# Performance work log

Hardware: AMD Instinct MI355X
Metric: run time of the kernel (lower is better)

Reference implementation:

```python
"""YOCO-style hybrid decoder trunk: gated DeltaNet layers, then differential-attention layers sharing one K/V.

Layers [0, DEPTH//2) use gated DeltaNet linear attention (chunked). Each has a combined q/k/v/z/beta/alpha
projection, a causal depthwise conv on q/k/v, L2-normalised q/k, per-head decay and a gated per-head RMSNorm.
The residual stream after the last DeltaNet layer (including its MLP) is projected once to a shared K/V.
Layers [DEPTH//2, DEPTH) use causal NoPE differential attention on that K/V, each with its own query
projection, lambda and sub-LN. Every layer ends with a squared-ReLU MLP. Each sub-layer is post-normalised:
x <- LayerNorm(alpha*x + f(x)).

Input x: (BATCH, SEQ, D_MODEL) float32. Output: (BATCH, SEQ, D_MODEL).
"""
import math
import jax, jax.numpy as jnp
from jax import lax

D_MODEL = 2048
BATCH = 8
SEQ = 4096
DEPTH = 4

N_A_LAYERS = DEPTH // 2
N_B_LAYERS = DEPTH - N_A_LAYERS
GDN_HEADS = 16
GDN_DK = 128
GDN_DV = 128
GDN_QK_WIDTH = GDN_HEADS * GDN_DK
GDN_V_WIDTH = GDN_HEADS * GDN_DV
GDN_CONV_CH = 2 * GDN_QK_WIDTH + GDN_V_WIDTH
GDN_PROJ = GDN_CONV_CH + GDN_V_WIDTH + 2 * GDN_HEADS
CONV_WIDTH = 4
CHUNK = 64
GDN_EPS = 1e-6
DIFF_HEADS = 16
DIFF_DK = D_MODEL // DIFF_HEADS // 2
DIFF_DV = 2 * DIFF_DK
DIFF_Q_WIDTH = 2 * DIFF_HEADS * DIFF_DK
DIFF_V_WIDTH = DIFF_HEADS * DIFF_DV
Q_BLOCK = 128
SUBLN_EPS = 1e-5
D_FF = 4 * D_MODEL
ALPHA = (2 * DEPTH) ** 0.25
BETA = (8 * DEPTH) ** -0.25
LN_EPS = 1e-5


def layer_norm(x, g, b):
    xf = x.astype(jnp.float32)
    mu = jnp.mean(xf, axis=-1, keepdims=True)
    var = jnp.mean(jnp.square(xf - mu), axis=-1, keepdims=True)
    return ((xf - mu) * lax.rsqrt(var + LN_EPS) * g + b).astype(x.dtype)


def rms_norm(x, w, eps):
    xf = x.astype(jnp.float32)
    return (xf * lax.rsqrt(jnp.mean(jnp.square(xf), axis=-1, keepdims=True) + eps) * w).astype(x.dtype)


def l2_normalize(x):
    xf = x.astype(jnp.float32)
    return xf * lax.rsqrt(jnp.sum(jnp.square(xf), axis=-1, keepdims=True) + GDN_EPS)


def causal_conv_silu(u, w):
    S = u.shape[1]
    K = w.shape[0]
    up = jnp.pad(u, ((0, 0), (K - 1, 0), (0, 0)))
    y = up[:, 0:S] * w[0]
    for j in range(1, K):
        y = y + up[:, j:j + S] * w[j]
    return jax.nn.silu(y)


def gated_delta_rule_chunked(q, k, v, g, beta):
    """q,k: [B,H,S,dk] (unit-norm k, scaled q); v: [B,H,S,dv]; g (log decay), beta: [B,H,S].
    Recurrence S_t = exp(g_t) S_{t-1} (I - beta_t k_t k_t^T) + beta_t k_t v_t^T, o_t = S_t^T q_t."""
    B, H, S, dk = q.shape
    dv = v.shape[-1]
    N = S // CHUNK
    q = q.reshape(B, H, N, CHUNK, dk)
    k = k.reshape(B, H, N, CHUNK, dk)
    v = v.reshape(B, H, N, CHUNK, dv)
    beta = beta.reshape(B, H, N, CHUNK)
    g = jnp.cumsum(g.reshape(B, H, N, CHUNK), axis=-1)
    causal = jnp.tril(jnp.ones((CHUNK, CHUNK), dtype=bool))
    strict = jnp.tril(jnp.ones((CHUNK, CHUNK), dtype=bool), k=-1)
    decay = jnp.exp(jnp.where(causal, g[..., :, None] - g[..., None, :], -jnp.inf))
    k_beta = k * beta[..., None]
    lower = jnp.where(strict, jnp.einsum('bhnid,bhnjd->bhnij', k_beta, k) * decay, 0.0)
    tri = lower + jnp.eye(CHUNK, dtype=lower.dtype)
    rhs = jnp.concatenate([v * beta[..., None], k_beta * jnp.exp(g)[..., None]], axis=-1)
    sol = lax.linalg.triangular_solve(tri, rhs, left_side=True, lower=True, unit_diagonal=True)
    u, w = sol[..., :dv], sol[..., dv:]
    attn_intra = jnp.einsum('bhnid,bhnjd->bhnij', q, k) * decay

    def step(state, inp):
        q_n, k_n, u_n, w_n, g_n, a_n = inp
        v_new = u_n - jnp.einsum('bhck,bhkv->bhcv', w_n, state)
        o = (jnp.einsum('bhck,bhkv->bhcv', q_n * jnp.exp(g_n)[..., None], state)
             + jnp.einsum('bhij,bhjv->bhiv', a_n, v_new))
        g_last = g_n[..., -1]
        state = (state * jnp.exp(g_last)[..., None, None]
                 + jnp.einsum('bhck,bhcv->bhkv', k_n * jnp.exp(g_last[..., None] - g_n)[..., None], v_new))
        return state, o

    to_front = lambda t: jnp.moveaxis(t, 2, 0)
    xs = (to_front(q), to_front(k), to_front(u), to_front(w), to_front(g), to_front(attn_intra))
    state0 = jnp.zeros((B, H, dk, dv), jnp.float32)
    _, o = lax.scan(step, state0, xs)
    return jnp.moveaxis(o, 0, 2).reshape(B, H, S, dv)


def gated_deltanet(x, w_in, conv_w, a_log, dt_bias, norm_w, w_out):
    B, S, _ = x.shape
    p = x @ w_in
    qkv = causal_conv_silu(p[..., :GDN_CONV_CH], conv_w)
    z = p[..., GDN_CONV_CH:GDN_CONV_CH + GDN_V_WIDTH]
    b = p[..., GDN_CONV_CH + GDN_V_WIDTH:GDN_CONV_CH + GDN_V_WIDTH + GDN_HEADS]
    a = p[..., GDN_CONV_CH + GDN_V_WIDTH + GDN_HEADS:]
    q = l2_normalize(qkv[..., :GDN_QK_WIDTH].reshape(B, S, GDN_HEADS, GDN_DK)) * (GDN_DK ** -0.5)
    k = l2_normalize(qkv[..., GDN_QK_WIDTH:2 * GDN_QK_WIDTH].reshape(B, S, GDN_HEADS, GDN_DK))
    v = qkv[..., 2 * GDN_QK_WIDTH:].reshape(B, S, GDN_HEADS, GDN_DV).astype(jnp.float32)
    beta = jax.nn.sigmoid(b.astype(jnp.float32))
    g = -jnp.exp(a_log.astype(jnp.float32)) * jax.nn.softplus(a.astype(jnp.float32) + dt_bias.astype(jnp.float32))
    tr = lambda t: jnp.swapaxes(t, 1, 2)
    o = gated_delta_rule_chunked(tr(q), tr(k), tr(v), tr(g), tr(beta))
    o = jnp.swapaxes(o, 1, 2).astype(x.dtype)
    o = rms_norm(o, norm_w, GDN_EPS) * jax.nn.silu(z.reshape(B, S, GDN_HEADS, GDN_DV))
    return o.reshape(B, S, GDN_V_WIDTH) @ w_out


def shared_kv(x, w_kv):
    B, S, _ = x.shape
    kv = x @ w_kv
    k = kv[..., :DIFF_Q_WIDTH].reshape(B, S, DIFF_HEADS, 2, DIFF_DK).transpose(0, 2, 3, 1, 4)
    v = kv[..., DIFF_Q_WIDTH:].reshape(B, S, DIFF_HEADS, DIFF_DV).transpose(0, 2, 1, 3)
    return k, v


def diff_attention(x, w_q, lam_params, subln_w, w_o, k_sh, v_sh, lambda_init):
    B, S, _ = x.shape
    nb = S // Q_BLOCK
    q = (x @ w_q).reshape(B, S, DIFF_HEADS, 2, DIFF_DK).transpose(0, 2, 3, 1, 4)
    qb = q.reshape(B, DIFF_HEADS, 2, nb, Q_BLOCK, DIFF_DK).transpose(3, 0, 1, 2, 4, 5)
    lp = lam_params.astype(jnp.float32)
    lam = jnp.exp(jnp.sum(lp[0] * lp[1])) - jnp.exp(jnp.sum(lp[2] * lp[3])) + lambda_init
    k_pos = jnp.arange(S)
    scale = DIFF_DK ** -0.5

    def block(args):
        q_i, i = args
        s = jnp.einsum('bhcqd,bhckd->bhcqk', q_i, k_sh).astype(jnp.float32) * scale
        q_pos = i * Q_BLOCK + jnp.arange(Q_BLOCK)
        s = jnp.where(k_pos[None, :] <= q_pos[:, None], s, -jnp.inf)
        p = jax.nn.softmax(s, axis=-1)
        attn = p[:, :, 0] - lam * p[:, :, 1]
        return jnp.einsum('bhqk,bhkv->bhqv', attn.astype(v_sh.dtype), v_sh)

    o = lax.map(block, (qb, jnp.arange(nb)))
    o = o.transpose(1, 2, 0, 3, 4).reshape(B, DIFF_HEADS, S, DIFF_DV)
    o = rms_norm(o, subln_w, SUBLN_EPS) * (1.0 - lambda_init)
    return o.transpose(0, 2, 1, 3).reshape(B, S, DIFF_V_WIDTH) @ w_o


def sq_relu_mlp(x, w_up, w_down):
    return jnp.square(jax.nn.relu(x @ w_up)) @ w_down


def setup_inputs(seed: int = 0) -> dict:
    key = jax.random.key(seed)
    ks = jax.random.split(key, 16)
    nrm = lambda k, shape, scale: jax.random.normal(k, shape, jnp.float32) * scale
    x = nrm(ks[0], (BATCH, SEQ, D_MODEL), 1.0)
    gdn_w_in = nrm(ks[1], (N_A_LAYERS, D_MODEL, GDN_PROJ), D_MODEL ** -0.5)
    gdn_conv_w = nrm(ks[2], (N_A_LAYERS, CONV_WIDTH, GDN_CONV_CH), CONV_WIDTH ** -0.5)
    gdn_a_log = jnp.log(jax.random.uniform(ks[3], (N_A_LAYERS, GDN_HEADS), jnp.float32, 1.0, 16.0))
    dt = jnp.exp(jax.random.uniform(ks[4], (N_A_LAYERS, GDN_HEADS), jnp.float32, math.log(1e-3), math.log(1e-1)))
    gdn_dt_bias = dt + jnp.log(-jnp.expm1(-dt))
    gdn_norm_w = 1.0 + nrm(ks[5], (N_A_LAYERS, GDN_DV), 0.02)
    gdn_w_out = nrm(ks[6], (N_A_LAYERS, GDN_V_WIDTH, D_MODEL), GDN_V_WIDTH ** -0.5 * BETA)
    diff_w_q = nrm(ks[7], (N_B_LAYERS, D_MODEL, DIFF_Q_WIDTH), D_MODEL ** -0.5)
    diff_lambda = nrm(ks[8], (N_B_LAYERS, 4, DIFF_DK), 0.1)
    diff_subln_w = 1.0 + nrm(ks[9], (N_B_LAYERS, DIFF_DV), 0.02)
    diff_w_o = nrm(ks[10], (N_B_LAYERS, DIFF_V_WIDTH, D_MODEL), DIFF_V_WIDTH ** -0.5 * BETA)
    shared_w_kv = nrm(ks[11], (D_MODEL, DIFF_Q_WIDTH + DIFF_V_WIDTH), D_MODEL ** -0.5)
    mlp_w_up = nrm(ks[12], (DEPTH, D_MODEL, D_FF), D_MODEL ** -0.5)
    mlp_w_down = nrm(ks[13], (DEPTH, D_FF, D_MODEL), D_FF ** -0.5 * BETA)
    ln_g = 1.0 + nrm(ks[14], (DEPTH, 2, D_MODEL), 0.02)
    ln_b = nrm(ks[15], (DEPTH, 2, D_MODEL), 0.02)
    return {"x": x, "gdn_w_in": gdn_w_in, "gdn_conv_w": gdn_conv_w, "gdn_a_log": gdn_a_log,
            "gdn_dt_bias": gdn_dt_bias, "gdn_norm_w": gdn_norm_w, "gdn_w_out": gdn_w_out,
            "diff_w_q": diff_w_q, "diff_lambda": diff_lambda, "diff_subln_w": diff_subln_w,
            "diff_w_o": diff_w_o, "shared_w_kv": shared_w_kv, "mlp_w_up": mlp_w_up,
            "mlp_w_down": mlp_w_down, "ln_g": ln_g, "ln_b": ln_b}


def reference(x, gdn_w_in, gdn_conv_w, gdn_a_log, gdn_dt_bias, gdn_norm_w, gdn_w_out,
              diff_w_q, diff_lambda, diff_subln_w, diff_w_o, shared_w_kv, mlp_w_up,
              mlp_w_down, ln_g, ln_b):
    k_sh = None
    v_sh = None
    for l in range(DEPTH):
        if l < N_A_LAYERS:
            h = gated_deltanet(x, gdn_w_in[l], gdn_conv_w[l], gdn_a_log[l], gdn_dt_bias[l],
                               gdn_norm_w[l], gdn_w_out[l])
        else:
            j = l - N_A_LAYERS
            lambda_init = 0.8 - 0.6 * math.exp(-0.3 * l)
            h = diff_attention(x, diff_w_q[j], diff_lambda[j], diff_subln_w[j], diff_w_o[j],
                               k_sh, v_sh, lambda_init)
        x = layer_norm(ALPHA * x + h, ln_g[l, 0], ln_b[l, 0])
        x = layer_norm(ALPHA * x + sq_relu_mlp(x, mlp_w_up[l], mlp_w_down[l]), ln_g[l, 1], ln_b[l, 1])
        if l == N_A_LAYERS - 1:
            k_sh, v_sh = shared_kv(x, shared_w_kv)
    return x
```

## Files before the change

kernel.hip:

```cpp
#include <hip/hip_runtime.h>
#include <hip/hip_bf16.h>
#include <cstdio>
#include <cstdint>
#include <cmath>

namespace pg8 {
#define PG8_LAS __attribute__((address_space(3)))
typedef unsigned short bf16_t;
typedef short bf16x8 __attribute__((ext_vector_type(8)));
typedef float f32x4 __attribute__((ext_vector_type(4)));
typedef unsigned u32x4 __attribute__((ext_vector_type(4)));
constexpr int BM = 256, BK = 64, HALF = 128, HTB = HALF * BK * 2  , STAGE_BYTES = 8 * HTB, NXCD = 8, WGM = 8;

__host__ __device__ __forceinline__ int lds_byte(int r, int c) { const int st = (r >> 4) * 2 + (c >> 5), rr = r & 15, cc = c & 31, ob = rr * 64 + cc * 2; return st * 1024 + (ob ^ (((ob >> 9) & 1) << 5)); }
__host__ __device__ __forceinline__ void stage_rc(int b, int& R, int& C) { const int st = b / 1024, sb = b % 1024, swz = sb ^ (((sb >> 9) & 1) << 5); R = (st >> 1) * 16 + swz / 64; C = (st & 1) * 32 + (swz % 64) / 2; }
__host__ __device__ __forceinline__ int perm32(int rho) { const int n = rho >> 4, i = rho & 15; return 8 * (i >> 2) + 4 * n + (i & 3); }

struct Unit { int pm, pn; };
struct Gemm { const bf16_t* A; const bf16_t* Bt; int M, N, K, lda; };

struct StaticOrder {
    int nM, nN, nwg, G, c;
    __host__ __device__ void init(int M, int N, int G_, int c_) { nM = M / BM; nN = N / BM; nwg = nM * nN; G = G_; c = c_; }
    __host__ __device__ bool next(int i, Unit& u) const {
        const long L = (long)i * G + c; if (L >= nwg) return false;
        int wgid = (int)L; { const int q = nwg / NXCD, r = nwg % NXCD, xcd = wgid % NXCD, off = wgid / NXCD; wgid = (xcd < r ? xcd * (q + 1) : r * (q + 1) + (xcd - r) * q) + off; }
        const int nig = WGM * nN, gid = wgid / nig, fm = gid * WGM, gsz = (nM - fm) < WGM ? (nM - fm) : WGM;
        u.pm = fm + ((wgid % nig) % gsz); u.pn = (wgid % nig) / gsz; return true;
    }
    __device__ __forceinline__ void a_ready(const Unit&) const {}
    __device__ __forceinline__ void done(const Unit&) const {}
};

__device__ __forceinline__ unsigned cvt_pk_bf16(float lo, float hi) { unsigned r; asm volatile("v_cvt_pk_bf16_f32 %0, %1, %2" : "=v"(r) : "v"(lo), "v"(hi)); return r; }

template <int ACT> struct EpiStore {
    static constexpr bool PERM = true, AFTER_DRAIN = false;
    bf16_t* O; int ldc; int split_cols; size_t split_stride; int scale_tile; float scale0; bf16_t* halo;
    __device__ __forceinline__ void operator()(const f32x4 (&acc)[2][2][4][2], const Unit& u, int wr, int wc, int fr, int fq) const {
        const int row0 = u.pm * BM + wr * 64 + fr; int colt = u.pn * BM; bf16_t* base = O;
        int t = 0; if (split_cols) { t = colt / split_cols; base += (size_t)t * split_stride; colt -= t * split_cols; }
        const float sc = (t == scale_tile) ? scale0 : 1.f;
        const int col0 = colt + wc * 32 + 8 * fq;
#pragma unroll
        for (int ai = 0; ai < 2; ++ai)
#pragma unroll
            for (int m = 0; m < 4; ++m) { const int row = row0 + ai * HALF + m * 16; bf16_t* rowp = base + (size_t)row * ldc + col0;
#pragma unroll
                for (int bj = 0; bj < 2; ++bj) { f32x4 v0 = acc[ai][bj][m][0], v1 = acc[ai][bj][m][1];
                    if (ACT == 1) {
#pragma unroll
                        for (int e = 0; e < 4; ++e) { const float a = fmaxf(v0[e], 0.f), b = fmaxf(v1[e], 0.f); v0[e] = a * a; v1[e] = b * b; } }
                    v0 = v0 * sc; v1 = v1 * sc; u32x4 w; w.x = cvt_pk_bf16(v0[0], v0[1]); w.y = cvt_pk_bf16(v0[2], v0[3]); w.z = cvt_pk_bf16(v1[0], v1[1]); w.w = cvt_pk_bf16(v1[2], v1[3]);
                    if (O != nullptr) *(u32x4*)(rowp + bj * HALF) = w; else asm volatile("" :: "v"(w));
                    if (halo != nullptr && m == 3 && fr >= 13) { const int c = col0 + bj * HALF; if (c < 6144) *(u32x4*)(halo + ((size_t)(row >> 6) * 3 + (fr - 13)) * 6144 + c) = w; }
                } }
    }
};
struct EpiResid {
    static constexpr bool PERM = false, AFTER_DRAIN = false;
    const float* yin; float* yout; const float* mu; const float* rstd; const float* g; const float* b; int ldc; float alpha;
    __device__ __forceinline__ void operator()(const f32x4 (&acc)[2][2][4][2], const Unit& u, int wr, int wc, int fr, int fq) const {
        const int row0 = u.pm * BM + wr * 64 + fr; const int col0 = u.pn * BM + wc * 32 + 4 * fq;
#pragma unroll
        for (int ai = 0; ai < 2; ++ai)
#pragma unroll
            for (int m = 0; m < 4; ++m) { const int row = row0 + ai * HALF + m * 16; const float mr = mu[row], rs = rstd[row]; const size_t off = (size_t)row * ldc + col0;
#pragma unroll
                for (int bj = 0; bj < 2; ++bj)
#pragma unroll
                    for (int n = 0; n < 2; ++n) { const f32x4 yv = *(const f32x4*)(yin + off + bj * HALF + n * 16);
                        const f32x4 gv = *(const f32x4*)(g + col0 + bj * HALF + n * 16), bv = *(const f32x4*)(b + col0 + bj * HALF + n * 16);
                        const f32x4 xv = ((yv - mr) * rs) * gv + bv;
                        *(f32x4*)(yout + off + bj * HALF + n * 16) = xv * alpha + acc[ai][bj][m][n]; }
                if (m & 1) asm volatile("" ::: "memory"); }
    }
};

template <class Epi, class Sched, bool ALIGN_EPI = false, bool SP2 = false>
__device__ __forceinline__ void gemm_phase(PG8_LAS unsigned char* lds, const Gemm g, const Sched& S, const Epi& E) {
    int tid_ = threadIdx.x; asm volatile("" : "+v"(tid_));
    const int tid = tid_, wid = __builtin_amdgcn_readfirstlane(tid >> 6), lane = tid & 63, wr = wid >> 2, wc = wid & 3, fr = lane & 15, fq = lane >> 4;
    const int K = g.K, nt = K / BK, lda = g.lda;
    unsigned voffA[2], voffB[2];
#pragma unroll
    for (int i = 0; i < 2; ++i) { int R, C; stage_rc(tid * 16 + i * 8192, R, C); const int Rb = Epi::PERM ? ((R & ~31) + perm32(R & 31)) : R;
        voffA[i] = (unsigned)(R * lda + C) * 2u; voffB[i] = (unsigned)(Rb * K + C) * 2u; }
    const size_t kstep = (size_t)(BK * 2);
    const size_t hA = (size_t)HALF * lda * 2, hB = (size_t)HALF * K * 2;
    const size_t tA = 2 * hA, tB = 2 * hB;
    const unsigned ldsw = (unsigned)wid * 1024u;
    const int aoff = lds_byte(wr * 64 + fr, fq * 8), boff = lds_byte(wc * 32 + fr, fq * 8);
#define PG8_SA(b, h) (((b) * 2 + (h)) * HTB)
#define PG8_SB(b, h) ((4 + (b) * 2 + (h)) * HTB)
#define PG8_STAGE(bufoff, gbase, voff) do { _Pragma("unroll") for (int _i = 0; _i < 2; ++_i) \
        __builtin_amdgcn_global_load_lds((const unsigned*)((const char*)(gbase) + (voff)[_i]), (PG8_LAS unsigned*)(lds + (bufoff) + ldsw + _i * 8192), 16, 0, 0); } while (0)
#define PG8_LDA(dst, b, h) do { _Pragma("unroll") for (int m = 0; m < 4; ++m) _Pragma("unroll") for (int k = 0; k < 2; ++k) dst[m][k] = *(const PG8_LAS bf16x8*)(lds + PG8_SA(b, h) + aoff + m * 2048 + k * 1024); } while (0)
#define PG8_LDB(dst, b, h) do { _Pragma("unroll") for (int n = 0; n < 2; ++n) _Pragma("unroll") for (int k = 0; k < 2; ++k) dst[n][k] = *(const PG8_LAS bf16x8*)(lds + PG8_SB(b, h) + boff + n * 2048 + k * 1024); } while (0)
#define PG8_MMA(ai, bj, At, Bt) do { __builtin_amdgcn_s_setprio(1); _Pragma("unroll") for (int m = 0; m < 4; ++m) _Pragma("unroll") for (int n = 0; n < 2; ++n) _Pragma("unroll") for (int k = 0; k < 2; ++k) \
        acc[ai][bj][m][n] = __builtin_amdgcn_mfma_f32_16x16x32_bf16(Bt[n][k], At[m][k], acc[ai][bj][m][n], 0, 0, 0); __builtin_amdgcn_s_setprio(0); } while (0)
#define PG8_WAIT_V(n) asm volatile("s_waitcnt vmcnt(" #n ")" ::: "memory")
#define PG8_WAIT_L(n) asm volatile("s_waitcnt lgkmcnt(" #n ")" ::: "memory")
#define PG8_BAR __builtin_amdgcn_s_barrier()
#define PG8_SCHED __builtin_amdgcn_sched_barrier(0)
    Unit cur, nxt; int ui = 0;
    if (!S.next(0, cur)) return;
    f32x4 acc[2][2][4][2];
#pragma unroll
    for (int a = 0; a < 2; ++a)
#pragma unroll
        for (int b = 0; b < 2; ++b)
#pragma unroll
            for (int m = 0; m < 4; ++m)
#pragma unroll
                for (int n = 0; n < 2; ++n) acc[a][b][m][n] = (f32x4){0.f, 0.f, 0.f, 0.f};
    bf16x8 At[4][2], B0[2][2], B1[2][2];
    const char* cA = (const char*)g.A + (size_t)cur.pm * tA; const char* cB = (const char*)g.Bt + (size_t)cur.pn * tB;
    S.a_ready(cur);
    if constexpr (SP2) {
        PG8_STAGE(PG8_SB(0, 0), cB, voffB); PG8_STAGE(PG8_SB(0, 1), cB + hB, voffB); PG8_STAGE(PG8_SA(0, 0), cA, voffA); PG8_STAGE(PG8_SA(0, 1), cA + hA, voffA);
        if (wr == 1) PG8_BAR;
        PG8_WAIT_V(2); PG8_BAR;
        PG8_STAGE(PG8_SB(1, 0), cB + kstep, voffB); PG8_STAGE(PG8_SA(1, 0), cA + kstep, voffA); PG8_STAGE(PG8_SB(1, 1), cB + hB + kstep, voffB);
        PG8_WAIT_V(6); PG8_BAR;
    } else {
        PG8_STAGE(PG8_SB(0, 0), cB, voffB); PG8_STAGE(PG8_SA(0, 0), cA, voffA); PG8_STAGE(PG8_SB(0, 1), cB + hB, voffB); PG8_STAGE(PG8_SA(0, 1), cA + hA, voffA);
        if (wr == 1) PG8_BAR;
        PG8_WAIT_V(4); PG8_BAR;
        PG8_STAGE(PG8_SB(1, 0), cB + kstep, voffB); PG8_STAGE(PG8_SA(1, 0), cA + kstep, voffA); PG8_STAGE(PG8_SB(1, 1), cB + hB + kstep, voffB);
        PG8_WAIT_V(6); PG8_BAR;
    }
    for (;;) {
        const bool has_next = S.next(ui + 1, nxt);
        const char* nA = has_next ? (const char*)g.A + (size_t)nxt.pm * tA : cA; const char* nB = has_next ? (const char*)g.Bt + (size_t)nxt.pn * tB : cB;
        for (int t = 0; t < nt; t += 2) {
            const bool last = (t == nt - 2);
            const char* a1 = cA + (size_t)(t + 1) * kstep;
            const char* a2 = last ? nA : cA + (size_t)(t + 2) * kstep; const char* b2 = last ? nB : cB + (size_t)(t + 2) * kstep;
            const char* a3 = a2 + kstep; const char* b3 = b2 + kstep;
            if (last && has_next) S.a_ready(nxt);
            if constexpr (SP2) {
            PG8_LDB(B0, 0, 0); PG8_LDB(B1, 0, 1); PG8_SCHED; PG8_LDA(At, 0, 0); PG8_STAGE(PG8_SA(1, 1), a1 + hA, voffA);
            PG8_WAIT_V(8); PG8_WAIT_L(0); PG8_BAR; PG8_MMA(0, 0, At, B0); PG8_MMA(0, 1, At, B1); PG8_BAR; PG8_SCHED;
            PG8_LDA(At, 0, 1); PG8_STAGE(PG8_SB(0, 0), b2, voffB); PG8_STAGE(PG8_SB(0, 1), b2 + hB, voffB); PG8_STAGE(PG8_SA(0, 0), a2, voffA);
            PG8_WAIT_V(8); PG8_WAIT_L(0); PG8_BAR; PG8_MMA(1, 0, At, B0); PG8_MMA(1, 1, At, B1); PG8_BAR; PG8_SCHED;
            PG8_LDB(B0, 1, 0); PG8_LDB(B1, 1, 1); PG8_SCHED; PG8_LDA(At, 1, 0); PG8_STAGE(PG8_SA(0, 1), a2 + hA, voffA);
            PG8_WAIT_V(8); PG8_WAIT_L(0); PG8_BAR; PG8_MMA(0, 0, At, B0); PG8_MMA(0, 1, At, B1); PG8_BAR; PG8_SCHED;
            PG8_LDA(At, 1, 1); PG8_STAGE(PG8_SB(1, 0), b3, voffB); PG8_STAGE(PG8_SB(1, 1), b3 + hB, voffB); PG8_STAGE(PG8_SA(1, 0), a3, voffA);
            PG8_WAIT_V(8); PG8_WAIT_L(0); PG8_BAR; PG8_MMA(1, 0, At, B0); PG8_MMA(1, 1, At, B1); PG8_BAR; PG8_SCHED;
            } else {
            PG8_LDB(B0, 0, 0); PG8_SCHED; PG8_LDA(At, 0, 0); PG8_STAGE(PG8_SA(1, 1), a1 + hA, voffA);
            PG8_WAIT_L(8); PG8_BAR; PG8_WAIT_L(0); PG8_MMA(0, 0, At, B0); PG8_BAR; PG8_SCHED;
            PG8_LDB(B1, 0, 1); PG8_STAGE(PG8_SB(0, 0), b2, voffB);
            PG8_BAR; PG8_WAIT_L(0); PG8_MMA(0, 1, At, B1); PG8_BAR;
            PG8_LDA(At, 0, 1); PG8_STAGE(PG8_SA(0, 0), a2, voffA);
            PG8_BAR; PG8_WAIT_L(0); PG8_MMA(1, 0, At, B0); PG8_BAR; PG8_SCHED;
            PG8_STAGE(PG8_SB(0, 1), b2 + hB, voffB);
            PG8_WAIT_V(6); PG8_BAR; PG8_MMA(1, 1, At, B1); PG8_BAR;
            PG8_LDB(B0, 1, 0); PG8_SCHED; PG8_LDA(At, 1, 0); PG8_STAGE(PG8_SA(0, 1), a2 + hA, voffA);
            PG8_WAIT_L(8); PG8_BAR; PG8_WAIT_L(0); PG8_MMA(0, 0, At, B0); PG8_BAR; PG8_SCHED;
            PG8_LDB(B1, 1, 1); PG8_STAGE(PG8_SB(1, 0), b3, voffB);
            PG8_BAR; PG8_WAIT_L(0); PG8_MMA(0, 1, At, B1); PG8_BAR;
            PG8_LDA(At, 1, 1); PG8_STAGE(PG8_SA(1, 0), a3, voffA);
            PG8_BAR; PG8_WAIT_L(0); PG8_MMA(1, 0, At, B0); PG8_BAR; PG8_SCHED;
            PG8_STAGE(PG8_SB(1, 1), b3 + hB, voffB);
            PG8_WAIT_V(6); PG8_BAR; PG8_MMA(1, 1, At, B1); PG8_BAR;
            }
        }
        if constexpr (ALIGN_EPI) { if (wr == 0) PG8_BAR; }
        if constexpr (!Epi::AFTER_DRAIN) { E(acc, cur, wr, wc, fr, fq); S.done(cur); }
        if (!has_next) break;
#pragma unroll
        for (int a = 0; a < 2; ++a)
#pragma unroll
            for (int b = 0; b < 2; ++b)
#pragma unroll
                for (int m = 0; m < 4; ++m)
#pragma unroll
                    for (int n = 0; n < 2; ++n) acc[a][b][m][n] = (f32x4){0.f, 0.f, 0.f, 0.f};
        cur = nxt; cA = nA; cB = nB; ++ui;
        if constexpr (ALIGN_EPI) { if (wr == 1) PG8_BAR; }
    }
    PG8_WAIT_V(0);
    if constexpr (!ALIGN_EPI) { if (wr == 0) PG8_BAR; }
    PG8_BAR;
#undef PG8_SA
#undef PG8_SB
#undef PG8_STAGE
#undef PG8_LDA
#undef PG8_LDB
#undef PG8_MMA
#undef PG8_WAIT_V
#undef PG8_WAIT_L
#undef PG8_BAR
#undef PG8_SCHED
}
}
#include <hip/hip_bf16.h>
namespace attn_body {
using bf16=__hip_bfloat16;
using bf16x8=__attribute__((ext_vector_type(8)))short;
using s16x4=__attribute__((ext_vector_type(4)))short;
using f32x16=__attribute__((ext_vector_type(16)))float;
using u32x4=__attribute__((ext_vector_type(4)))unsigned;
constexpr int BATCH=8,SEQ=4096,D=64,DM=2048;
constexpr int NW=8,QBLK=32,QB=QBLK*NW,KVBLK=64,NQB=SEQ/QB;
constexpr int ATTN_PITCH=DM, ATTN_UNIT_ROWS=QB;
__device__ __forceinline__ int crow(int r,int hi){return (r&3)+8*(r>>2)+4*hi;}
#define SBAR() __builtin_amdgcn_sched_barrier(0)
__device__ __forceinline__ void cmask(f32x16&p0,f32x16&p1,int jb,int qrel,int hi){
  const float NEG=-INFINITY; int kb=64*jb+4*hi;
  #pragma unroll
  for(int r=0;r<16;++r){int kv=kb+(r&3)+8*(r>>2); if(kv>qrel)p0[r]=NEG; if(kv+32>qrel)p1[r]=NEG;}
}

constexpr int NSLOT=3, SLOTB=8192;
constexpr int LDS_K=0, LDS_V=NSLOT*SLOTB, LDS_WS=2*NSLOT*SLOTB, LDS_OST=LDS_WS+NW*64*4, LDS_BYTES=LDS_OST+NW*4096;
constexpr float C2=0.125f*1.4426950408889634f;
__device__ __forceinline__ void glds16(const void*gsrc,unsigned lds_dst){unsigned keep;
  asm volatile("s_mov_b32 %0, m0\n\ts_mov_b32 m0, %2\n\ts_nop 0\n\tglobal_load_lds_dwordx4 %1, off\n\ts_mov_b32 m0, %0":"=&s"(keep):"v"(gsrc),"s"(lds_dst):"memory");}
__device__ __forceinline__ float max3f(float a,float b,float c){float r;asm("v_max3_f32 %0, %1, %2, %3":"=v"(r):"v"(a),"v"(b),"v"(c));return r;}
__device__ __forceinline__ float max2f(float a,float b){float r;asm("v_max_f32_e32 %0, %1, %2":"=v"(r):"v"(a),"v"(b));return r;}
__device__ __forceinline__ float fadd_s(float a,float b){float r;asm("v_add_f32_e32 %0, %1, %2":"=v"(r):"v"(a),"v"(b));return r;}
__device__ __forceinline__ float fsub_s(float a,float b){float r;asm("v_sub_f32_e32 %0, %1, %2":"=v"(r):"v"(a),"v"(b));return r;}
typedef float f32x2_t __attribute__((ext_vector_type(2))); typedef __bf16 bf16x2_t __attribute__((ext_vector_type(2)));
__device__ __forceinline__ unsigned cvtpk_s(float lo,float hi){f32x2_t v={lo,hi};bf16x2_t b=__builtin_convertvector(v,bf16x2_t);return __builtin_bit_cast(unsigned,b);}
#define WAIT_BAR(N) asm volatile("s_waitcnt vmcnt(" #N ") lgkmcnt(0)\n\ts_barrier":::"memory")

__device__ __forceinline__ void qkt(f32x16&p0,f32x16&p1,const char*Kslot,const bf16x8*qr,const f32x16&negm,int r32,int hi){
  const char*kb=Kslot+hi*1024+r32*16;
  #pragma unroll
  for(int d0=0;d0<4;++d0){
    const bf16x8 b0=*reinterpret_cast<const bf16x8*>(kb+d0*2048);
    const bf16x8 b1=*reinterpret_cast<const bf16x8*>(kb+d0*2048+512);
    if(d0==0){p0=__builtin_amdgcn_mfma_f32_32x32x16_bf16(b0,qr[0],negm,0,0,0);p1=__builtin_amdgcn_mfma_f32_32x32x16_bf16(b1,qr[0],negm,0,0,0);}
    else{p0=__builtin_amdgcn_mfma_f32_32x32x16_bf16(b0,qr[d0],p0,0,0,0);p1=__builtin_amdgcn_mfma_f32_32x32x16_bf16(b1,qr[d0],p1,0,0,0);}}
}
typedef __attribute__((address_space(3))) const char* lds_cptr;
typedef short v4i16_t __attribute__((ext_vector_type(4)));
__device__ __forceinline__ void kload8(bf16x8*kf,lds_cptr kp){
  kf[0]=*(const __attribute__((address_space(3))) bf16x8*)(kp);      kf[1]=*(const __attribute__((address_space(3))) bf16x8*)(kp+512);
  kf[2]=*(const __attribute__((address_space(3))) bf16x8*)(kp+2048); kf[3]=*(const __attribute__((address_space(3))) bf16x8*)(kp+2560);
  kf[4]=*(const __attribute__((address_space(3))) bf16x8*)(kp+4096); kf[5]=*(const __attribute__((address_space(3))) bf16x8*)(kp+4608);
  kf[6]=*(const __attribute__((address_space(3))) bf16x8*)(kp+6144); kf[7]=*(const __attribute__((address_space(3))) bf16x8*)(kp+6656);
}
__device__ __forceinline__ void kload2(bf16x8*kf,lds_cptr kp,int j){ kf[2*j]=*(const __attribute__((address_space(3))) bf16x8*)(kp+j*2048); kf[2*j+1]=*(const __attribute__((address_space(3))) bf16x8*)(kp+j*2048+512); }
__device__ __forceinline__ s16x4 vtr(lds_cptr p){ return __builtin_bit_cast(s16x4,__builtin_amdgcn_ds_read_tr16_b64_v4i16((__attribute__((address_space(3))) v4i16_t*)p)); }
__device__ __forceinline__ float rowmax(const f32x16&p0,const f32x16&p1){
  float a=max3f(p0[0],p0[1],p1[0]),b=max3f(p0[2],p0[3],p1[1]);a=max3f(a,p1[2],p1[3]);
  #pragma unroll
  for(int r=4;r<16;r+=4){a=max3f(a,p0[r],p0[r+1]);b=max3f(b,p0[r+2],p0[r+3]);a=max3f(a,p1[r],p1[r+1]);b=max3f(b,p1[r+2],p1[r+3]);}
  const float m=max2f(a,b);
  auto rr=__builtin_amdgcn_permlane32_swap(__float_as_uint(m),__float_as_uint(m),false,false);
  return max2f(__uint_as_float(rr[0]),__uint_as_float(rr[1]));
}
__device__ __forceinline__ void pv(f32x16*o,int vb,bf16x8 pa0,bf16x8 pa1,bf16x8 pa2,bf16x8 pa3){
  #pragma unroll
  for(int d0=0;d0<2;++d0){s16x4 lo[4],hi[4];
    #pragma unroll
    for(int ks=0;ks<4;++ks){
      asm volatile("ds_read_b64_tr_b16 %0,%1 offset:%c2":"=&v"(lo[ks]):"v"(vb),"i"(d0*4096+ks*1024):"memory");
      asm volatile("ds_read_b64_tr_b16 %0,%1 offset:%c2":"=&v"(hi[ks]):"v"(vb),"i"(d0*4096+ks*1024+512):"memory");}
    asm volatile("s_waitcnt lgkmcnt(0)":::"memory");SBAR();
    #define PK(k) (bf16x8){lo[k][0],lo[k][1],lo[k][2],lo[k][3],hi[k][0],hi[k][1],hi[k][2],hi[k][3]}
    o[d0]=__builtin_amdgcn_mfma_f32_32x32x16_bf16(pa0,PK(0),o[d0],0,0,0);
    o[d0]=__builtin_amdgcn_mfma_f32_32x32x16_bf16(pa1,PK(1),o[d0],0,0,0);
    o[d0]=__builtin_amdgcn_mfma_f32_32x32x16_bf16(pa2,PK(2),o[d0],0,0,0);
    o[d0]=__builtin_amdgcn_mfma_f32_32x32x16_bf16(pa3,PK(3),o[d0],0,0,0);
    #undef PK
  }
}

#ifndef ATTN_STORE16
#define ATTN_STORE16(p,v) (*(u32x4*)(p)=(v))
#endif
template<int THRL> __device__ __forceinline__ void attn_unit(int b,int qkcol,int vcol,int ocol,int qb,const bf16*Q,const bf16*__restrict__ K,const bf16*__restrict__ V,bf16*O,char*shm){
  int tid_=threadIdx.x; asm volatile("":"+v"(tid_));
  const int tid=tid_,lane=tid&63,r32=lane&31,hi=lane>>5; const int wid=__builtin_amdgcn_readfirstlane(tid>>6);
  const long rowbase=(long)b*SEQ; const int q0=qb*QB;
  const bf16*Qw=Q+(rowbase+q0+wid*QBLK)*DM+qkcol;
  const bf16*Kh=K+rowbase*DM+qkcol,*Vh=V+rowbase*DM+vcol;
  const unsigned lds0=(unsigned)(uintptr_t)shm;
  float*wsf=(float*)(shm+LDS_WS)+wid*64;
  const bf16*ksrc=Kh+(long)lane*DM+wid*8;
  const bf16*vsrc=Vh+(long)(16*(wid&3)+(lane>>2))*DM+(wid>>2)*32+(lane&3)*8;
  const unsigned kdst=lds0+LDS_K+wid*1024, vdst=lds0+LDS_V+wid*1024;
  #define DMA_K(t,slot) glds16(ksrc+(long)(t)*KVBLK*DM,(unsigned)__builtin_amdgcn_readfirstlane(kdst+(slot)))
  #define DMA_V(t,slot) glds16(vsrc+(long)(t)*KVBLK*DM,(unsigned)__builtin_amdgcn_readfirstlane(vdst+(slot)))
  const int vb0=(int)(lds0+LDS_V)+((lane>>4)&1)*32+(lane&3)*8+(4*hi+((lane&15)>>2))*64;
  const char*Kbase=shm+LDS_K; bf16x8 kf[8];
  const lds_cptr shm3=(lds_cptr)shm; const lds_cptr kp0=shm3+LDS_K+hi*1024+r32*16; const lds_cptr vp0=shm3+LDS_V+((lane>>4)&1)*32+(lane&3)*8+(4*hi+((lane&15)>>2))*64;
  const int NT=(q0+QB)/KVBLK;
  DMA_K(0,0);DMA_V(0,0);DMA_K(1,SLOTB);
  bf16x8 qr[4];
  #pragma unroll
  for(int d0=0;d0<4;++d0)qr[d0]=*reinterpret_cast<const bf16x8*>(&Qw[(long)r32*DM+d0*16+hi*8]);
  float mhat=0.f,l_reg=0.f;f32x16 o[2];o[0]=f32x16{};o[1]=f32x16{};f32x16 negm=f32x16{};asm volatile("":"+v"(negm));
  const int qrel=wid*QBLK+r32;
  #define CMASK(P0,P1,t) do{int jb_=(t)-(NT-4); if(jb_>=0)cmask(P0,P1,jb_,qrel,hi);}while(0)
  bool resc=false;
  #define START(P0,P1) do{ const float rm=rowmax(P0,P1); resc=false; \
    { const float dl=rm; mhat=fadd_s(mhat,dl); \
      _Pragma("unroll") for(int r=0;r<16;++r){P0[r]=fsub_s(P0[r],dl);P1[r]=fsub_s(P1[r],dl);} \
      _Pragma("unroll") for(int r=0;r<16;++r)negm[r]=-mhat; asm volatile("":"+v"(negm)); } \
    _Pragma("unroll") for(int r=0;r<16;++r)P0[r]=__builtin_amdgcn_exp2f(P0[r]); }while(0)
  #define RESC() do{ if(resc){ asm volatile("s_waitcnt lgkmcnt(0)":::"memory"); \
      _Pragma("unroll") for(int d_=0;d_<2;++d_) _Pragma("unroll") for(int r=0;r<16;++r)o[d_][r]*=wsf[crow(r,hi)]; } }while(0)
  f32x16 pA0,pA1,pB0,pB1;
  int sl_prev=0,sl_cur=0,sl_next=SLOTB;
  #define ROT() do{sl_prev=sl_cur;sl_cur=sl_next;sl_next=(sl_next==(NSLOT-1)*SLOTB)?0:sl_next+SLOTB;}while(0)
  DMA_K(2,2*SLOTB);
  WAIT_BAR(3);
  qkt(pA0,pA1,Kbase,qr,negm,r32,hi);asm volatile("s_nop 15\n\ts_nop 7":"+v"(pA0),"+v"(pA1));CMASK(pA0,pA1,0);
  START(pA0,pA1);
  _Pragma("unroll") for(int r=0;r<16;++r)pA1[r]=__builtin_amdgcn_exp2f(pA1[r]);
  WAIT_BAR(0);
  DMA_K(3,0);DMA_V(1,SLOTB);
  ROT();
  kload8(kf,kp0+sl_cur);
  WAIT_BAR(2);
  s16x4 vlo[8],vhi[8]; u32x4 pw0,pw1,pw2,pw3;
  #define PKW(P,B) cvtpk_s(P[B],P[B+1])
  #define PAF(k) __builtin_bit_cast(bf16x8,pw##k)
  #define VFR(i) (bf16x8){vlo[i][0],vlo[i][1],vlo[i][2],vlo[i][3],vhi[i][0],vhi[i][1],vhi[i][2],vhi[i][3]}
  #define PIN(x) asm volatile("":"+v"(x))
  #define MX3(a,b,c) __builtin_fmaxf(__builtin_fmaxf((a),(b)),(c))
  #define GAPA(MF,A0,A1,A2,A3,W0,W1,PW) do{ MF; sacc+=A0; sacc+=A1; sacc+=A2; sacc+=A3; PIN(sacc); W0; W1; PIN(PW); SBAR(); }while(0)
  #define EX(v) __builtin_amdgcn_exp2f(v)
  #define GAPB(MF,X,B) do{ MF; X[B]=EX(X[B]); X[B+1]=EX(X[B+1]); X[B+2]=EX(X[B+2]); X[B+3]=EX(X[B+3]); PIN(X); SBAR(); }while(0)
  #define VRD(i) do{ vlo[i]=vtr(vp_+(((i)>>2)*4096+((i)&3)*1024)); vhi[i]=vtr(vp_+(((i)>>2)*4096+((i)&3)*1024+512)); }while(0)
  #define KRD(G,j) do{ if(G){ kload2(kf,kp0+sl_next,j); SBAR(); } }while(0)
  #define STEP(C0,C1,P0,P1,t,GK,GV,GL) do{ SBAR(); \
    const lds_cptr vp_=vp0+sl_prev; \
    VRD(0); SBAR(); float sacc=(P0[0]+P0[1]); \
    GAPA(C0=__builtin_amdgcn_mfma_f32_32x32x16_bf16(kf[0],qr[0],negm,0,0,0), P0[2],P0[3],P0[4],P0[5],     pw0[0]=PKW(P0,0), pw0[1]=PKW(P0,2), pw0); \
    VRD(4); SBAR(); GAPA(C1=__builtin_amdgcn_mfma_f32_32x32x16_bf16(kf[1],qr[0],negm,0,0,0), P0[6],P0[7],P0[8],P0[9],     pw0[2]=PKW(P0,4), pw0[3]=PKW(P0,6), pw0); \
    VRD(1); SBAR(); GAPA(C0=__builtin_amdgcn_mfma_f32_32x32x16_bf16(kf[2],qr[1],C0,0,0,0),   P0[10],P0[11],P0[12],P0[13], pw1[0]=PKW(P0,8), pw1[1]=PKW(P0,10), pw1); \
    VRD(5); SBAR(); GAPA(C1=__builtin_amdgcn_mfma_f32_32x32x16_bf16(kf[3],qr[1],C1,0,0,0),   P0[14],P0[15],P1[0],P1[1],   pw1[2]=PKW(P0,12),pw1[3]=PKW(P0,14), pw1); \
    VRD(2); SBAR(); GAPA(C0=__builtin_amdgcn_mfma_f32_32x32x16_bf16(kf[4],qr[2],C0,0,0,0),   P1[2],P1[3],P1[4],P1[5],     pw2[0]=PKW(P1,0), pw2[1]=PKW(P1,2), pw2); \
    VRD(6); SBAR(); GAPA(C1=__builtin_amdgcn_mfma_f32_32x32x16_bf16(kf[5],qr[2],C1,0,0,0),   P1[6],P1[7],P1[8],P1[9],     pw2[2]=PKW(P1,4), pw2[3]=PKW(P1,6), pw2); \
    VRD(3); SBAR(); GAPA(C0=__builtin_amdgcn_mfma_f32_32x32x16_bf16(kf[6],qr[3],C0,0,0,0),   P1[10],P1[11],P1[12],P1[13], pw3[0]=PKW(P1,8), pw3[1]=PKW(P1,10), pw3); \
    VRD(7); SBAR(); GAPA(C1=__builtin_amdgcn_mfma_f32_32x32x16_bf16(kf[7],qr[3],C1,0,0,0),   P1[14],P1[15],0.f,0.f,       pw3[2]=PKW(P1,12),pw3[3]=PKW(P1,14), pw3); \
    l_reg+=sacc; \
    if(GK){DMA_K((t)+3,sl_cur);} if(GV){DMA_V((t)+1,sl_next);} \
    CMASK(C0,C1,t); \
    { float a=MX3(C0[0],C0[1],C1[0]),b=MX3(C0[2],C0[3],C1[1]); a=MX3(a,C1[2],C1[3]); \
      _Pragma("unroll") for(int r=4;r<16;r+=4){a=MX3(a,C0[r],C0[r+1]);b=MX3(b,C0[r+2],C0[r+3]);a=MX3(a,C1[r],C1[r+1]);b=MX3(b,C1[r+2],C1[r+3]);} \
      float rm=__builtin_fmaxf(a,b); { auto rr=__builtin_amdgcn_permlane32_swap(__float_as_uint(rm),__float_as_uint(rm),false,false); rm=__builtin_fmaxf(__uint_as_float(rr[0]),__uint_as_float(rr[1])); } \
      resc=false; \
      if(__builtin_expect(__any(rm>(float)THRL),0)){ const float dl=__builtin_fmaxf(rm,0.f); mhat+=dl; \
        _Pragma("unroll") for(int r=0;r<16;++r){C0[r]-=dl;C1[r]-=dl;} \
        _Pragma("unroll") for(int r=0;r<16;++r)negm[r]=-mhat; asm volatile("":"+v"(negm)); \
        const float f=__builtin_amdgcn_exp2f(-dl); l_reg*=f; if(hi==0)wsf[r32]=f; resc=true; } } \
    SBAR(); \
    GAPB(o[0]=__builtin_amdgcn_mfma_f32_32x32x16_bf16(PAF(0),VFR(0),o[0],0,0,0), C0,0); \
    GAPB(o[1]=__builtin_amdgcn_mfma_f32_32x32x16_bf16(PAF(0),VFR(4),o[1],0,0,0), C0,4); \
    KRD(GL,0); GAPB(o[0]=__builtin_amdgcn_mfma_f32_32x32x16_bf16(PAF(1),VFR(1),o[0],0,0,0), C0,8); \
    KRD(GL,1); GAPB(o[1]=__builtin_amdgcn_mfma_f32_32x32x16_bf16(PAF(1),VFR(5),o[1],0,0,0), C0,12); \
    KRD(GL,2); GAPB(o[0]=__builtin_amdgcn_mfma_f32_32x32x16_bf16(PAF(2),VFR(2),o[0],0,0,0), C1,0); \
    KRD(GL,3); GAPB(o[1]=__builtin_amdgcn_mfma_f32_32x32x16_bf16(PAF(2),VFR(6),o[1],0,0,0), C1,4); \
    GAPB(o[0]=__builtin_amdgcn_mfma_f32_32x32x16_bf16(PAF(3),VFR(3),o[0],0,0,0), C1,8); \
    GAPB(o[1]=__builtin_amdgcn_mfma_f32_32x32x16_bf16(PAF(3),VFR(7),o[1],0,0,0), C1,12); \
    }while(0)
  int t=1;
  #undef CMASK
  #define CMASK(P0,P1,t) do{}while(0)
  for(;t+5<NT;t+=2){
    STEP(pB0,pB1,pA0,pA1,t,true,true,true);     WAIT_BAR(2); RESC(); ROT();
    STEP(pA0,pA1,pB0,pB1,t+1,true,true,true);   WAIT_BAR(2); RESC(); ROT();
  }
  #undef CMASK
  #define CMASK(P0,P1,t) do{int jb_=(t)-(NT-4); if(jb_>=0)cmask(P0,P1,jb_,qrel,hi);}while(0)
  #define ENDW(tt) do{ if((tt)+3<NT){WAIT_BAR(2);} else if((tt)+2<NT){WAIT_BAR(1);} else {WAIT_BAR(0);} }while(0)
  for(;t+1<NT;t+=2){
    STEP(pB0,pB1,pA0,pA1,t,(t+3<NT),(t+1<NT),(t+1<NT));       ENDW(t);   RESC(); ROT();
    STEP(pA0,pA1,pB0,pB1,t+1,(t+4<NT),(t+2<NT),(t+2<NT));     ENDW(t+1); RESC(); ROT();
  }
  STEP(pB0,pB1,pA0,pA1,NT-1,false,false,false); RESC();
  { float sacc=pB0[0]+pB0[1]; _Pragma("unroll") for(int r=2;r<16;++r)sacc+=pB0[r]; _Pragma("unroll") for(int r=0;r<16;++r)sacc+=pB1[r]; l_reg+=sacc;
    pw0=(u32x4){PKW(pB0,0),PKW(pB0,2),PKW(pB0,4),PKW(pB0,6)};pw1=(u32x4){PKW(pB0,8),PKW(pB0,10),PKW(pB0,12),PKW(pB0,14)};pw2=(u32x4){PKW(pB1,0),PKW(pB1,2),PKW(pB1,4),PKW(pB1,6)};pw3=(u32x4){PKW(pB1,8),PKW(pB1,10),PKW(pB1,12),PKW(pB1,14)};
    SBAR(); pv(o,vb0+sl_cur,PAF(0),PAF(1),PAF(2),PAF(3)); }
  #undef PKW
  #undef PAF
  #undef VFR
  #undef PIN
  #undef MX3
  #undef GAPA
  #undef GAPB
  #undef EX
  #undef VRD
  #undef KRD
  #undef STEP
  #undef ENDW
  {auto rr=__builtin_amdgcn_permlane32_swap(__float_as_uint(l_reg),__float_as_uint(l_reg),false,false);l_reg=__uint_as_float(rr[0])+__uint_as_float(rr[1]);}
  if(hi==0)wsf[32+r32]=l_reg;asm volatile("s_waitcnt lgkmcnt(0)":::"memory");
  float rli[16];
  #pragma unroll
  for(int r=0;r<16;++r)rli[r]=__builtin_amdgcn_rcpf(wsf[32+crow(r,hi)]);
  bf16*Ow=O+(rowbase+q0+wid*QBLK)*DM+ocol;
  { bf16*stg=(bf16*)(shm+LDS_OST)+wid*2048;
    #pragma unroll
    for(int r=0;r<16;++r){const int orow=crow(r,hi);
      #pragma unroll
      for(int d0=0;d0<2;++d0)stg[orow*64+d0*32+r32]=__float2bfloat16(o[d0][r]*rli[r]);}
    asm volatile("s_waitcnt lgkmcnt(0)":::"memory");
    #pragma unroll
    for(int i=0;i<4;++i){const int row=i*8+(lane>>3),ch=lane&7; const u32x4 v=*(const u32x4*)(stg+row*64+ch*8); ATTN_STORE16(Ow+(long)row*DM+ch*8,v);} }
  asm volatile("s_waitcnt lgkmcnt(0)\n\ts_barrier":::"memory");
  #undef DMA_K
  #undef DMA_V
  #undef CMASK
  #undef START
  #undef RESC
  #undef ROT
}
constexpr int ATTN_LDS_BYTES=LDS_BYTES;
struct AttnTensors { const bf16* Q; const bf16* K; const bf16* V; bf16* O0; bf16* O1; };
struct AttnUnit { int b, h, c, e, qb; };
struct StaticOrder {
  int vcu, G;
  __device__ __forceinline__ explicit StaticOrder(int grid,int block):vcu((grid%8==0)?(block%8)*(grid/8)+block/8:block),G(grid){}
  __device__ __forceinline__ bool next(int i,AttnUnit&u)const{ const int per=32; const int trip=vcu+(i/per)*G; if(trip>=BATCH*16*2)return false; const int j=i%per;
    u.b=trip>>5; u.h=(trip>>1)&15; u.c=trip&1; u.e=j>>4; u.qb=15-(j&15); return true; }
  __device__ __forceinline__ void a_ready(const AttnUnit&)const{}
  __device__ __forceinline__ void done(const AttnUnit&)const{}
};
template<class Sched,int THRL=8> __device__ __forceinline__ void attn_phase(char*lds,const AttnTensors&T,const Sched&S){
  AttnUnit u;
  for(int i=0;S.next(i,u);++i){ S.a_ready(u); attn_unit<THRL>(u.b,u.h*128+u.c*64,u.h*128+u.e*64,u.h*128+u.e*64,u.qb,T.Q,T.K,T.V,u.c?T.O1:T.O0,lds); S.done(u); }
}
#undef SBAR
#undef WAIT_BAR
}

constexpr int NWAVES = 8;
#ifndef MK_PER_PHASE
#define MK_PER_PHASE 0
#endif

constexpr int BATCH = 8, SEQ = 4096, DMODEL = 2048, MROWS = BATCH * SEQ, DFF = 8192, NHEADS = 16, HD = 128;
constexpr int GDN_PROJ = 8224, GDN_MAIN = 8192, CONVC = 6144, NCG = MROWS / 64;
constexpr float ALPHA_RES = 1.6817928305074292f;
constexpr float LN_EPS = 1e-5f, GDN_EPS = 1e-6f, SUBLN_EPS = 1e-5f;
constexpr int N_PHASES = 39;

constexpr size_t MiB = 1u << 20;
constexpr size_t WS_CTL = 0, CTL_ZERO_BYTES = 1 * MiB;
constexpr size_t WS_ONES = 1 * MiB, WS_ZEROS = WS_ONES + 8192, WS_MU = WS_ONES + 65536, WS_RSTD = WS_MU + 131072;
constexpr size_t WS_BETA = 2 * MiB, WS_G = 4 * MiB;
constexpr size_t WS_HALO = 9 * MiB;
constexpr size_t WS_WA = 27 * MiB, WS_WB = 60 * MiB;
constexpr size_t WS_ATTN = 27 * MiB;
constexpr size_t WS_XB = 92 * MiB;
constexpr size_t WS_Y = 220 * MiB;
constexpr size_t WS_R1 = 476 * MiB;
constexpr size_t WS_END = 988 * MiB;
constexpr size_t QTR = 128 * MiB;
constexpr int CW_TMO = 0;
constexpr int CW_BAR = 4096;

constexpr int RING_OFF = 0, RING_BYTES = 131072;
constexpr int LDSCTL_OFF = RING_BYTES, MISC_OFF = LDSCTL_OFF + 320;
constexpr int LDS_BYTES = 147456;
static_assert(MISC_OFF + 128 <= LDS_BYTES, "LDS map");

#define GAS __attribute__((address_space(1)))
#define LAS __attribute__((address_space(3)))
typedef unsigned short bf16;
typedef unsigned v4u __attribute__((ext_vector_type(4)));
typedef unsigned v2u __attribute__((ext_vector_type(2)));
typedef float f32x4 __attribute__((ext_vector_type(4)));
typedef float f32x16 __attribute__((ext_vector_type(16)));
typedef short bf16x8 __attribute__((ext_vector_type(8)));
typedef GAS unsigned gu32;
typedef GAS unsigned long long gu64;
#define RLX_AGENT __ATOMIC_RELAXED, __HIP_MEMORY_SCOPE_AGENT
#define LDS_WAIT() asm volatile("s_waitcnt lgkmcnt(0)" ::: "memory")
#define VM_WAIT() asm volatile("s_waitcnt vmcnt(0)" ::: "memory")
#define WG_BAR() asm volatile("s_waitcnt lgkmcnt(0)\n\ts_barrier" ::: "memory")
typedef float f32x2_t_ __attribute__((ext_vector_type(2))); typedef __bf16 bf16x2_t_ __attribute__((ext_vector_type(2)));
__device__ __forceinline__ unsigned pk2(float lo, float hi) { f32x2_t_ v = {lo, hi}; bf16x2_t_ b = __builtin_convertvector(v, bf16x2_t_); return __builtin_bit_cast(unsigned, b); }
__device__ __forceinline__ unsigned f2bf(float f) { return pk2(f, 0.f) & 0xffffu; }
__device__ __forceinline__ float bflo(unsigned w) { return __builtin_bit_cast(float, w << 16); }
__device__ __forceinline__ float bfhi(unsigned w) { return __builtin_bit_cast(float, w & 0xffff0000u); }
__device__ __forceinline__ float bf2f(bf16 h) { return __builtin_bit_cast(float, (unsigned)h << 16); }
__device__ __forceinline__ float fast_exp(float x) { return __builtin_amdgcn_exp2f(x * 1.4426950408889634f); }
__device__ __forceinline__ float silu_f(float x) { return x * __builtin_amdgcn_rcpf(1.f + __expf(-x)); }

#define XB_TMO      128
#define XB_XCNT(j)  (256  + 64 * (j))
#define XB_XSUB(j)  (1280 + 64 * (j))
#define XB_XGEN(j)  (2304 + 64 * (j))
#define XB_TOP      3328
#define XB_TOPGEN   3392
#define XCD_BAR_WORDS 3456
#define XB_SPIN_CAP (1u << 18)

__device__ __forceinline__ unsigned xb_ld(unsigned* p)              { return __hip_atomic_load(p, __ATOMIC_RELAXED, __HIP_MEMORY_SCOPE_AGENT); }
__device__ __forceinline__ unsigned xb_add(unsigned* p, unsigned v) { return __hip_atomic_fetch_add(p, v, __ATOMIC_RELAXED, __HIP_MEMORY_SCOPE_AGENT); }
__device__ __forceinline__ unsigned xb_xcc_id() { return (unsigned)__builtin_amdgcn_s_getreg((3 << 11) | 20) & 0xFu; }
#define XB_SPIN(cond, bar) do { unsigned _sp = 0; while (cond) { __builtin_amdgcn_s_sleep(1); \
    if ((++_sp & 255u) == 0u) { if (xb_ld(&(bar)[XB_TMO])) break; if (_sp > XB_SPIN_CAP) { atomicAdd(&(bar)[XB_TMO], 1u); break; } } } } while (0)

struct XcdBarrier {
    unsigned* bar; unsigned x;
    volatile LAS unsigned* st;
};
__device__ __forceinline__ XcdBarrier xcd_barrier_post(unsigned* bar, volatile LAS unsigned* st) {
    XcdBarrier b; b.bar = bar; b.x = xb_xcc_id(); b.st = st;
    if (threadIdx.x == 0) (void)xb_add(&bar[XB_XCNT(b.x)], 1u);
    return b;
}
__device__ __forceinline__ void xcd_barrier_complete(unsigned* bar, unsigned x, unsigned& nloc, unsigned& nx) {
    const unsigned G = gridDim.x * gridDim.y * gridDim.z;
    unsigned sum, cnt, mine, sp = 0u;
    for (;;) {
        sum = 0u; cnt = 0u; mine = 0u;
#pragma unroll
        for (unsigned j = 0; j < 16; ++j) { const unsigned c = xb_ld(&bar[XB_XCNT(j)]); sum += c; cnt += (c > 0u) ? 1u : 0u; mine = (j == x) ? c : mine; }
        if (sum == G) break;
        __builtin_amdgcn_s_sleep(1);
        if ((++sp & 255u) == 0u) { if (xb_ld(&bar[XB_TMO])) break; if (sp > XB_SPIN_CAP) { atomicAdd(&bar[XB_TMO], 1u); break; } }
    }
    nloc = mine > 0u ? mine : 1u; nx = cnt > 0u ? cnt : 1u;
}
__device__ __forceinline__ void xcd_barrier(const XcdBarrier& b) {
    asm volatile("s_waitcnt vmcnt(0)" ::: "memory");
    __syncthreads();
    if (threadIdx.x == 0) {
        unsigned* bar = b.bar;
        __builtin_amdgcn_s_waitcnt(0);
        unsigned nloc = b.st[0], nx = b.st[1];
        if (nloc == 0u) { xcd_barrier_complete(bar, b.x, nloc, nx); b.st[0] = nloc; b.st[1] = nx; }
        const unsigned old = xb_add(&bar[XB_XSUB(b.x)], 1u);
        const unsigned gen = old / nloc;
        if (old + 1u == (gen + 1u) * nloc) {
            __builtin_amdgcn_fence(__ATOMIC_RELEASE, "agent");
            asm volatile("s_waitcnt vmcnt(0)" ::: "memory");
            const unsigned og = xb_add(&bar[XB_TOP], 1u);
            const unsigned tg = og / nx;
            if (og + 1u == (tg + 1u) * nx) xb_add(&bar[XB_TOPGEN], 1u);
            else XB_SPIN(xb_ld(&bar[XB_TOPGEN]) == tg, bar);
            __builtin_amdgcn_fence(__ATOMIC_ACQUIRE, "agent");
            xb_add(&bar[XB_XGEN(b.x)], 1u);
            asm volatile("s_waitcnt vmcnt(0)" ::: "memory");
        } else {
            XB_SPIN(xb_ld(&bar[XB_XGEN(b.x)]) == gen, bar);
            __builtin_amdgcn_fence(__ATOMIC_ACQUIRE, "agent");
            asm volatile("s_waitcnt vmcnt(0)" ::: "memory");
        }
    }
    __syncthreads();
}

__device__ __forceinline__ float wave_sum(float v) {
#pragma unroll
    for (int o = 1; o < 64; o <<= 1) v += __shfl_xor(v, o);
    return v;
}
__device__ __forceinline__ float sum16(float v) {
    v += __shfl_xor(v, 1); v += __shfl_xor(v, 2); v += __shfl_xor(v, 4); v += __shfl_xor(v, 8); return v;
}
__device__ __forceinline__ void transpose_item(const float* W, int K, int ldw, int n_begin, int nblk, bf16* WT, int row_off, LAS float* scr, int item, int lane) {
    const int kb = item / nblk, nb = item % nblk, k0 = 64 * kb, n0 = 32 * nb;
    float wv[32];
#pragma unroll
    for (int i = 0; i < 32; ++i) wv[i] = W[(size_t)(k0 + 2 * i + (lane >> 5)) * ldw + n_begin + n0 + (lane & 31)];
#pragma unroll
    for (int i = 0; i < 32; ++i) scr[(2 * i + (lane >> 5)) * 33 + (lane & 31)] = wv[i];
    LDS_WAIT(); asm volatile("" ::: "memory");
    const int c = lane & 7;
#pragma unroll
    for (int j = 0; j < 4; ++j) { const int n = (lane >> 3) + 8 * j; const LAS float* s = scr + (8 * c) * 33 + n;
        v4u o; o.x = pk2(s[0 * 33], s[1 * 33]); o.y = pk2(s[2 * 33], s[3 * 33]); o.z = pk2(s[4 * 33], s[5 * 33]); o.w = pk2(s[6 * 33], s[7 * 33]);
        *(GAS v4u*)(WT + (size_t)(row_off + n0 + n) * K + k0 + 8 * c) = o; }
    LDS_WAIT(); asm volatile("" ::: "memory");
}
__device__ __forceinline__ void convert_w(LAS unsigned char* lds, int gw, int NGW, int wave, int lane, const float* W, int K, int ldw, int n_begin, int ncols, bf16* WT, int row_off) {
    LAS float* scr = (LAS float*)(lds + RING_OFF + wave * 16384);
    const int nblk = ncols / 32, nitems = (K / 64) * nblk;
    for (int it = gw; it < nitems; it += NGW) transpose_item(W, K, ldw, n_begin, nblk, WT, row_off, scr, it, lane);
}
__device__ __forceinline__ void row_to_bf16(const float* xrow, bf16* orow, int lane) {
    const GAS f32x4* xr = (const GAS f32x4*)xrow + lane; GAS v2u* o8 = (GAS v2u*)orow + lane;
#pragma unroll
    for (int j = 0; j < 8; ++j) { const f32x4 v = xr[64 * j]; v2u w; w.x = pk2(v.x, v.y); w.y = pk2(v.z, v.w); o8[64 * j] = w; }
}
__device__ __forceinline__ void ln_row(const float* yrow, const float* g, const float* b, float* mu, float* rstd, bf16* xbrow, float* outrow, int lane) {
    const GAS f32x4* yr = (const GAS f32x4*)yrow + lane;
    f32x4 v[8]; float s = 0.f;
#pragma unroll
    for (int j = 0; j < 8; ++j) { v[j] = yr[64 * j]; s += (v[j].x + v[j].y) + (v[j].z + v[j].w); }
    const float mean = wave_sum(s) * (1.f / DMODEL); float s2 = 0.f;
#pragma unroll
    for (int j = 0; j < 8; ++j) { v[j] = v[j] - mean; s2 += (v[j].x * v[j].x + v[j].y * v[j].y) + (v[j].z * v[j].z + v[j].w * v[j].w); }
    const float rs = 1.f / sqrtf(wave_sum(s2) * (1.f / DMODEL) + LN_EPS);
    if (lane == 0) { *mu = mean; *rstd = rs; }
    const GAS f32x4* gr = (const GAS f32x4*)g + lane; const GAS f32x4* br = (const GAS f32x4*)b + lane;
#pragma unroll
    for (int j = 0; j < 8; ++j) { const f32x4 o = (v[j] * rs) * gr[64 * j] + br[64 * j];
        if (xbrow) { v2u w; w.x = pk2(o.x, o.y); w.y = pk2(o.z, o.w); ((GAS v2u*)xbrow + lane)[64 * j] = w; }
        if (outrow) ((GAS f32x4*)outrow + lane)[64 * j] = o; }
}

__device__ __forceinline__ void ln_pass(const float* y, const float* g, const float* b, float* mu, float* rstd, bf16* xb, float* outf, int gw, int NGW, int lane) {
    for (int m = gw; m < MROWS; m += 2 * NGW) {
        const int m1 = m + NGW;
        if (m1 >= MROWS) { ln_row(y + (size_t)m * DMODEL, g, b, mu + m, rstd + m, xb ? xb + (size_t)m * DMODEL : nullptr, outf ? outf + (size_t)m * DMODEL : nullptr, lane); continue; }
        const GAS f32x4* y0 = (const GAS f32x4*)(y + (size_t)m * DMODEL) + lane; const GAS f32x4* y1 = (const GAS f32x4*)(y + (size_t)m1 * DMODEL) + lane;
        f32x4 v0[8], v1[8]; float s0 = 0.f, s1 = 0.f;
#pragma unroll
        for (int j = 0; j < 8; ++j) { v0[j] = y0[64 * j]; v1[j] = y1[64 * j]; }
#pragma unroll
        for (int j = 0; j < 8; ++j) { s0 += (v0[j].x + v0[j].y) + (v0[j].z + v0[j].w); s1 += (v1[j].x + v1[j].y) + (v1[j].z + v1[j].w); }
#pragma unroll
        for (int o = 1; o < 64; o <<= 1) { s0 += __shfl_xor(s0, o); s1 += __shfl_xor(s1, o); }
        const float mean0 = s0 * (1.f / DMODEL), mean1 = s1 * (1.f / DMODEL); float q0 = 0.f, q1 = 0.f;
#pragma unroll
        for (int j = 0; j < 8; ++j) { v0[j] = v0[j] - mean0; v1[j] = v1[j] - mean1;
            q0 += (v0[j].x * v0[j].x + v0[j].y * v0[j].y) + (v0[j].z * v0[j].z + v0[j].w * v0[j].w); q1 += (v1[j].x * v1[j].x + v1[j].y * v1[j].y) + (v1[j].z * v1[j].z + v1[j].w * v1[j].w); }
#pragma unroll
        for (int o = 1; o < 64; o <<= 1) { q0 += __shfl_xor(q0, o); q1 += __shfl_xor(q1, o); }
        const float rs0 = 1.f / sqrtf(q0 * (1.f / DMODEL) + LN_EPS), rs1 = 1.f / sqrtf(q1 * (1.f / DMODEL) + LN_EPS);
        if (lane == 0) { mu[m] = mean0; rstd[m] = rs0; mu[m1] = mean1; rstd[m1] = rs1; }
        const GAS f32x4* gr = (const GAS f32x4*)g + lane; const GAS f32x4* br = (const GAS f32x4*)b + lane;
#pragma unroll
        for (int j = 0; j < 8; ++j) { const f32x4 gg = gr[64 * j], bb = br[64 * j]; const f32x4 o0 = (v0[j] * rs0) * gg + bb, o1 = (v1[j] * rs1) * gg + bb;
            if (xb) { v2u w0, w1; w0.x = pk2(o0.x, o0.y); w0.y = pk2(o0.z, o0.w); w1.x = pk2(o1.x, o1.y); w1.y = pk2(o1.z, o1.w);
                ((GAS v2u*)(xb + (size_t)m * DMODEL) + lane)[64 * j] = w0; ((GAS v2u*)(xb + (size_t)m1 * DMODEL) + lane)[64 * j] = w1; }
            if (outf) { ((GAS f32x4*)(outf + (size_t)m * DMODEL) + lane)[64 * j] = o0; ((GAS f32x4*)(outf + (size_t)m1 * DMODEL) + lane)[64 * j] = o1; } }
    }
}
#define MFMA32(a, b, c) __builtin_amdgcn_mfma_f32_32x32x16_bf16((a), (b), (c), 0, 0, 0)

__device__ __forceinline__ void ba_proj(const bf16* xb, const bf16* wt  , const float* a_log, const float* dt_bias, float* beta, float* g, int gw, int NGW, int lane) {
    const int r32 = lane & 31, hi = lane >> 5;
    for (int wu = gw; wu < MROWS / 32; wu += NGW) {
        const bf16* ap = xb + (size_t)(wu * 32 + r32) * DMODEL + 8 * hi; const bf16* bp = wt + (size_t)(GDN_MAIN + r32) * DMODEL + 8 * hi;
        f32x16 acc = {};
#pragma unroll 1
        for (int s0 = 0; s0 < DMODEL / 16; s0 += 8) {
            bf16x8 a[8], b[8];
#pragma unroll
            for (int s = 0; s < 8; ++s) { a[s] = *(const bf16x8*)(ap + (s0 + s) * 16); b[s] = *(const bf16x8*)(bp + (s0 + s) * 16); }
#pragma unroll
            for (int s = 0; s < 8; ++s) acc = MFMA32(a[s], b[s], acc);
        }
        const int j = r32 & 15; const float al = -__expf(a_log[j]), db = dt_bias[j];
#pragma unroll
        for (int r = 0; r < 16; ++r) { const int t = wu * 32 + (r & 3) + 8 * (r >> 2) + 4 * hi; const float v = acc[r];
            if (r32 < 16) beta[(size_t)t * 16 + j] = __builtin_amdgcn_rcpf(1.f + __expf(-v));
            else { const float z = v + db; const float sp = z > 20.f ? z : log1pf(__expf(z)); g[(size_t)t * 16 + j] = al * sp; } }
    }
}

typedef short bf16x4 __attribute__((ext_vector_type(4)));
#define MFMA16K16(a, b, c) __builtin_amdgcn_mfma_f32_16x16x16bf16_1k((a), (b), (c), 0, 0, 0)
constexpr int G2_TS = 136;
constexpr int G2_AS = 68, G2_ANS = 72;
constexpr int G2_A = 0, G2_GC = G2_A + 64 * G2_AS * 4, G2_BT = G2_GC + 256, G2_AN = G2_BT + 256, G2_TB = G2_AN + 64 * G2_ANS * 2, G2_Q = G2_TB + 2048, G2_K = G2_Q + 64 * G2_TS * 2, G2_V = G2_K + 64 * G2_TS * 2,
              G2_W = G2_V + 64 * G2_TS * 2, G2_END = G2_W + 64 * G2_TS * 2;
static_assert(G2_END <= RING_BYTES, "G2 LDS");
__device__ __forceinline__ bf16x4 pack4(f32x4 v) { v2u w; w.x = pk2(v[0], v[1]); w.y = pk2(v[2], v[3]); return __builtin_bit_cast(bf16x4, w); }
__device__ __forceinline__ void gdn_chunk_phase(LAS unsigned char* lds, bf16* p, const bf16* halo, const float* beta, float* g, bf16* wbuf, bf16* attn, const float* conv_w, int vcu, int G, bf16* palt = nullptr) {
#define G2_ST(off) ((palt ? palt + ((size_t)(off) & 0x7ffffffull) : p + (size_t)(off)))
    int tid_ = threadIdx.x; asm volatile("" : "+v"(tid_));
    const int tid0 = tid_, lane0 = tid0 & 63, wid0 = __builtin_amdgcn_readfirstlane(tid0 >> 6);
    LAS bf16* Qs = (LAS bf16*)(lds + G2_Q); LAS bf16* Ks = (LAS bf16*)(lds + G2_K); LAS bf16* Vs = (LAS bf16*)(lds + G2_V); LAS bf16* Ws = (LAS bf16*)(lds + G2_W);
    LAS float* As = (LAS float*)(lds + G2_A); LAS float* gcs = (LAS float*)(lds + G2_GC); LAS float* bts = (LAS float*)(lds + G2_BT);
    LAS bf16* An = (LAS bf16*)(lds + G2_AN); LAS bf16* Tb = (LAS bf16*)(lds + G2_TB);
    asm volatile("" : "+v"(Qs), "+v"(Ks), "+v"(Vs), "+v"(Ws), "+v"(As), "+v"(gcs), "+v"(bts), "+v"(An), "+v"(Tb));
    v4u rawv[3][5]; float gpre = 0.f, bpre = 0.f;
#define G2_LOAD_RAW(uu, LN, WD) do { const int cg_ = (uu) >> 4, h_ = (uu) & 15, n_ = cg_ & 63; const size_t r0_ = (size_t)cg_ * 64; const int cgp_l = (LN) & 15, tA_l = 8 * (WD) + 2 * ((LN) >> 4); \
        _Pragma("unroll") for (int X = 0; X < 3; ++X) { const int col_ = X * 2048 + h_ * HD + 8 * cgp_l; \
            _Pragma("unroll") for (int rr = 0; rr < 5; ++rr) { const int rel = tA_l - 3 + rr; v4u v = {0u, 0u, 0u, 0u}; \
                if (rel >= 0) v = *(const v4u*)(p + (r0_ + rel) * GDN_MAIN + col_); \
                else if (n_ > 0) v = *(const v4u*)(halo + ((size_t)(cg_ - 1) * 3 + (rel + 3)) * CONVC + col_); \
                rawv[X][rr] = v; } } \
        if ((WD) == 0) { gpre = g[(r0_ + (LN)) * 16 + h_]; bpre = beta[(r0_ + (LN)) * 16 + h_]; } } while (0)
    if (vcu < NCG * NHEADS) G2_LOAD_RAW(vcu, lane0, wid0);
    for (int u = vcu; u < NCG * NHEADS; u += G) {
        const int cg = u >> 4, h = u & 15; const size_t row0 = (size_t)cg * 64;
        int tl_ = tid0; asm volatile("" : "+v"(tl_));
        const int tid = tl_, lane = tid & 63, wid = __builtin_amdgcn_readfirstlane(tid >> 6), r32 = lane & 31, hi = lane >> 5;
        {
            const int cgp = lane & 15, sub = lane >> 4, tA = 8 * wid + 2 * sub;
#pragma unroll
            for (int X = 0; X < 3; ++X) {
                const int col = X * 2048 + h * HD + 8 * cgp;
                float raw[5][8];
                asm volatile("" : "+v"(rawv[X][0]), "+v"(rawv[X][1]), "+v"(rawv[X][2]), "+v"(rawv[X][3]), "+v"(rawv[X][4]));
#pragma unroll
                for (int rr = 0; rr < 5; ++rr) { const v4u v = rawv[X][rr];
                    raw[rr][0] = bflo(v.x); raw[rr][1] = bfhi(v.x); raw[rr][2] = bflo(v.y); raw[rr][3] = bfhi(v.y); raw[rr][4] = bflo(v.z); raw[rr][5] = bfhi(v.z); raw[rr][6] = bflo(v.w); raw[rr][7] = bfhi(v.w); }
                float o0[8], o1[8];
#pragma unroll
                for (int c = 0; c < 8; ++c) { o0[c] = 0.f; o1[c] = 0.f; }
#pragma unroll
                for (int j = 0; j < 4; ++j) { const f32x4 wa = *(const f32x4*)(conv_w + (size_t)j * CONVC + col), wb = *(const f32x4*)(conv_w + (size_t)j * CONVC + col + 4);
#pragma unroll
                    for (int c = 0; c < 8; ++c) { const float w = c < 4 ? wa[c] : wb[c - 4]; o0[c] += w * raw[j][c]; o1[c] += w * raw[j + 1][c]; } }
                float s0 = 0.f, s1 = 0.f;
#pragma unroll
                for (int c = 0; c < 8; ++c) { o0[c] = silu_f(o0[c]); o1[c] = silu_f(o1[c]); s0 += o0[c] * o0[c]; s1 += o1[c] * o1[c]; }
                if (X < 2) { s0 = sum16(s0); s1 = sum16(s1); const float sc = X == 0 ? 0.08838834764831845f : 1.f; const float f0 = sc * __builtin_amdgcn_rsqf(s0 + GDN_EPS), f1 = sc * __builtin_amdgcn_rsqf(s1 + GDN_EPS);
#pragma unroll
                    for (int c = 0; c < 8; ++c) { o0[c] *= f0; o1[c] *= f1; } }
                LAS bf16* T = X == 0 ? Qs : (X == 1 ? Ks : Vs);
                v4u w0, w1; w0.x = pk2(o0[0], o0[1]); w0.y = pk2(o0[2], o0[3]); w0.z = pk2(o0[4], o0[5]); w0.w = pk2(o0[6], o0[7]);
                w1.x = pk2(o1[0], o1[1]); w1.y = pk2(o1[2], o1[3]); w1.z = pk2(o1[4], o1[5]); w1.w = pk2(o1[6], o1[7]);
                *(LAS v4u*)(T + tA * G2_TS + 8 * cgp) = w0; *(LAS v4u*)(T + (tA + 1) * G2_TS + 8 * cgp) = w1;
                asm volatile("" ::: "memory");
            }
            if (wid == 0) {
                float gv = gpre;
#pragma unroll
                for (int o = 1; o < 64; o <<= 1) { const float t = __shfl_up(gv, o); if (lane >= o) gv += t; }
                gcs[lane] = gv; bts[lane] = bpre; if (!palt) g[(row0 + lane) * 16 + h] = gv;
            }
        }
        __syncthreads();
        if (u + G < NCG * NHEADS) G2_LOAD_RAW(u + G, lane, wid);
        {
            const int rb = (wid >> 1) & 1, cb = wid & 1; const bool isA = wid < 4;
            f32x16 acc = {};
            if (!(rb == 0 && cb == 1)) {
                const LAS bf16* Ar = (isA ? Ks : Qs) + (32 * rb + r32) * G2_TS + 8 * hi; const LAS bf16* Br = Ks + (32 * cb + r32) * G2_TS + 8 * hi;
#pragma unroll
                for (int s = 0; s < 8; ++s) acc = MFMA32(*(const LAS bf16x8*)(Ar + 16 * s), *(const LAS bf16x8*)(Br + 16 * s), acc);
            }
            const int j = 32 * cb + r32; const float gj = gcs[j];
            bf16* at = palt ? palt + (((size_t)u * 4096 + 0x4000000ull) & 0x7ffffffull) : attn + (size_t)u * 4096;
#pragma unroll
            for (int r = 0; r < 16; ++r) { const int i = 32 * rb + (r & 3) + 8 * (r >> 2) + 4 * hi; const float gi = gcs[i];
                if (isA) { const float d = (i > j) ? __expf(gi - gj) : 0.f; const float a = (i > j) ? bts[i] * acc[r] * d : 0.f; As[i * G2_AS + j] = a; An[i * G2_ANS + j] = (bf16)f2bf(-a); }
                else { const float d = (i >= j) ? __expf(gi - gj) : 0.f; at[i * 64 + j] = (bf16)f2bf((i >= j) ? acc[r] * d : 0.f); } }
        }
        __syncthreads();
        if (wid == 0) {
            const int b = lane >> 4, c = lane & 15; float t[16];
            const LAS float* Ab = As + (16 * b) * G2_AS + 16 * b;
#pragma unroll
            for (int i = 0; i < 16; ++i) {
                float ti = (i == c) ? 1.f : 0.f;
#pragma unroll
                for (int j4 = 0; j4 < (i + 3) / 4; ++j4) { const f32x4 a = *(const LAS f32x4*)(Ab + i * G2_AS + 4 * j4);
#pragma unroll
                    for (int k = 0; k < 4; ++k) if (4 * j4 + k < i) ti -= a[k] * t[4 * j4 + k]; }
                t[i] = ti;
            }
#pragma unroll
            for (int i = 0; i < 16; ++i) Tb[b * 256 + i * 16 + c] = (bf16)f2bf(t[i]);
        } else if (wid < 5) {
            const int tt = tid - 64, cgp = tt & 15, r0 = tt >> 4;
#pragma unroll
            for (int r = 0; r < 4; ++r) { const int i = r0 + 16 * r; const float e = __expf(gcs[i]); const v4u v = *(const LAS v4u*)(Qs + i * G2_TS + 8 * cgp); v4u w;
                w.x = pk2(bflo(v.x) * e, bfhi(v.x) * e); w.y = pk2(bflo(v.y) * e, bfhi(v.y) * e); w.z = pk2(bflo(v.z) * e, bfhi(v.z) * e); w.w = pk2(bflo(v.w) * e, bfhi(v.w) * e);
                *(v4u*)G2_ST((row0 + i) * GDN_MAIN + h * HD + 8 * cgp) = w; }
        } else {
            const float gl = gcs[63];
            for (int task = tid - 320; task < 256; task += 192) { const int dk = task & 127, th = task >> 7;
                bf16* dst = G2_ST((row0 + (dk >> 1)) * GDN_MAIN + 2048 + h * HD + (dk & 1) * 64 + 32 * th);
#pragma unroll
                for (int q = 0; q < 4; ++q) { float v[8];
#pragma unroll
                    for (int k = 0; k < 8; ++k) { const int tk = 32 * th + 8 * q + k; v[k] = bf2f(Ks[tk * G2_TS + dk]) * __expf(gl - gcs[tk]); }
                    v4u w; w.x = pk2(v[0], v[1]); w.y = pk2(v[2], v[3]); w.z = pk2(v[4], v[5]); w.w = pk2(v[6], v[7]); *(v4u*)(dst + 8 * q) = w; } }
        }
        __syncthreads();
        {
            const int nl = lane & 15, q = lane >> 4; const bool isK = wid >= 4;
            float rsc[16];
#pragma unroll
            for (int b = 0; b < 4; ++b)
#pragma unroll
                for (int r = 0; r < 4; ++r) { const int row = 16 * b + 4 * q + r; rsc[4 * b + r] = isK ? bts[row] * __expf(gcs[row]) : bts[row]; }
            bf16x4 Tq[4], Aq[6];
#pragma unroll
            for (int b = 0; b < 4; ++b) Tq[b] = *(const LAS bf16x4*)(Tb + b * 256 + nl * 16 + 4 * q);
            Aq[0] = *(const LAS bf16x4*)(An + (16 + nl) * G2_ANS + 4 * q);
            Aq[1] = *(const LAS bf16x4*)(An + (32 + nl) * G2_ANS + 4 * q);      Aq[2] = *(const LAS bf16x4*)(An + (32 + nl) * G2_ANS + 16 + 4 * q);
            Aq[3] = *(const LAS bf16x4*)(An + (48 + nl) * G2_ANS + 4 * q);      Aq[4] = *(const LAS bf16x4*)(An + (48 + nl) * G2_ANS + 16 + 4 * q);   Aq[5] = *(const LAS bf16x4*)(An + (48 + nl) * G2_ANS + 32 + 4 * q);
#pragma unroll
            for (int t = 0; t < 2; ++t) {
                const int cc = 32 * (wid & 3) + 16 * t + nl;
                const LAS bf16* src = (isK ? Ks : Vs) + cc;
                f32x4 R[4];
#pragma unroll
                for (int b = 0; b < 4; ++b)
#pragma unroll
                    for (int r = 0; r < 4; ++r) R[b][r] = rsc[4 * b + r] * bf2f(src[(16 * b + 4 * q + r) * G2_TS]);
                const f32x4 z4 = {0.f, 0.f, 0.f, 0.f};
                const f32x4 y0 = MFMA16K16(Tq[0], pack4(R[0]), z4); const bf16x4 y0b = pack4(y0);
                f32x4 c1 = MFMA16K16(Aq[0], y0b, R[1]);
                const f32x4 y1 = MFMA16K16(Tq[1], pack4(c1), z4); const bf16x4 y1b = pack4(y1);
                f32x4 c2 = MFMA16K16(Aq[1], y0b, R[2]); c2 = MFMA16K16(Aq[2], y1b, c2);
                const f32x4 y2 = MFMA16K16(Tq[2], pack4(c2), z4); const bf16x4 y2b = pack4(y2);
                f32x4 c3 = MFMA16K16(Aq[3], y0b, R[3]); c3 = MFMA16K16(Aq[4], y1b, c3); c3 = MFMA16K16(Aq[5], y2b, c3);
                const f32x4 y3 = MFMA16K16(Tq[3], pack4(c3), z4); const bf16x4 y3b = pack4(y3);
                if (!isK) {
                    bf16* dst = G2_ST((row0 + (cc & 63)) * GDN_MAIN + 4096 + h * HD + (cc >> 6) * 64 + 4 * q);
                    *(bf16x4*)(dst) = y0b; *(bf16x4*)(dst + 16) = y1b; *(bf16x4*)(dst + 32) = y2b; *(bf16x4*)(dst + 48) = y3b;
                } else {
#pragma unroll
                    for (int r = 0; r < 4; ++r) { Ws[(4 * q + r) * G2_TS + cc] = (bf16)y0b[r]; Ws[(16 + 4 * q + r) * G2_TS + cc] = (bf16)y1b[r]; Ws[(32 + 4 * q + r) * G2_TS + cc] = (bf16)y2b[r]; Ws[(48 + 4 * q + r) * G2_TS + cc] = (bf16)y3b[r]; }
                }
            }
        }
        __syncthreads();
#pragma unroll
        for (int k = 0; k < 2; ++k) { const int ch = tid + 512 * k, i = ch >> 4, c8 = ch & 15; *(v4u*)((palt ? palt + (((row0 + i) * DMODEL + h * HD + 8 * c8) & 0x7ffffffull) : wbuf + (row0 + i) * DMODEL + h * HD + 8 * c8)) = *(const LAS v4u*)(Ws + i * G2_TS + 8 * c8); }
    }
#undef G2_ST
#undef G2_LOAD_RAW
}

constexpr int G3_STS = 136, G3_VTS = 72;
constexpr int G3_ST = 0, G3_VT = 64 * G3_STS * 2, G3_END = G3_VT + 64 * G3_VTS * 2;
__device__ __forceinline__ void gdn_scan_phase(LAS unsigned char* lds, bf16* p, const bf16* wbuf, const bf16* attn, const float* g, int vcu, int G, bf16* oalt = nullptr) {
    int tid_ = threadIdx.x; asm volatile("" : "+v"(tid_));
    const int tid = tid_, lane = tid & 63, wid = __builtin_amdgcn_readfirstlane(tid >> 6), r32 = lane & 31, hi = lane >> 5;
    const int role = wid >> 2, a = (wid >> 1) & 1, bb = wid & 1, r = wid >> 1;
    LAS bf16* ST = (LAS bf16*)(lds + G3_ST); LAS bf16* VT = (LAS bf16*)(lds + G3_VT);
    for (int unit = vcu; unit < BATCH * NHEADS * 2; unit += G) {
        const int bh = unit >> 1, e = unit & 1, b = bh >> 4, h = bh & 15;
        for (int i = tid; i < G3_VT / 4; i += NWAVES * 64) ((LAS unsigned*)lds)[i] = 0u;
        f32x16 Sacc = {};
        __syncthreads();
        const bf16* aBase = role == 0 ? wbuf + (size_t)(32 * a + r32) * DMODEL + h * HD + 8 * hi : p + (size_t)(32 * a + r32) * GDN_MAIN + h * HD + 8 * hi;
        const size_t aPitch = role == 0 ? DMODEL : GDN_MAIN;
        const int dkr = 32 * r + r32;
        const bf16* kBase = p + (size_t)(dkr >> 1) * GDN_MAIN + 2048 + h * HD + (dkr & 1) * 64 + 8 * hi;
        const bf16* uBase = p + (size_t)(32 * bb + r32) * GDN_MAIN + 4096 + h * HD + e * 64 + 32 * a + 4 * hi;
        const bf16* pBase = attn + (size_t)(32 * a + r32) * 64 + 8 * hi;
        bf16* oBase = (oalt ? oalt : p + 4096) + h * HD + e * 64 + 32 * bb + r32; const size_t oPitch = oalt ? DMODEL : GDN_MAIN;
        const LAS bf16* sRd = ST + (32 * bb + r32) * G3_STS + 8 * hi; const LAS bf16* vRd = VT + (32 * bb + r32) * G3_VTS + 8 * hi;
        LAS bf16* vWr = VT + (32 * bb + r32) * G3_VTS + 32 * a + 4 * hi; LAS bf16* sWr = ST + (32 * bb + r32) * G3_STS + 32 * r + 4 * hi;
#define G3_LOAD_A(nn) do { const size_t row0_ = (size_t)b * SEQ + (size_t)(nn) * 64; \
            _Pragma("unroll") for (int s = 0; s < 8; ++s) Af[s] = *(const bf16x8*)(aBase + row0_ * aPitch + 16 * s); } while (0)
#define G3_LOAD_U(nn) do { const size_t row0_ = (size_t)b * SEQ + (size_t)(nn) * 64; \
            _Pragma("unroll") for (int q = 0; q < 4; ++q) Uf[q] = *(const v2u*)(uBase + row0_ * GDN_MAIN + 8 * q); } while (0)
#define G3_LOAD_PK(nn) do { const size_t row0_ = (size_t)b * SEQ + (size_t)(nn) * 64; \
            if (role == 1) { const bf16* pp_ = pBase + ((size_t)(b * 64 + (nn)) * 16 + h) * 4096; _Pragma("unroll") for (int s = 0; s < 4; ++s) Pf[s] = *(const bf16x8*)(pp_ + 16 * s); } \
            _Pragma("unroll") for (int s = 0; s < 4; ++s) Kf[s] = *(const bf16x8*)(kBase + row0_ * GDN_MAIN + 16 * s); \
            dd = __expf(g[(row0_ + 63) * 16 + h]); } while (0)
        bf16x8 Af[8], Kf[4], Pf[4]; v2u Uf[4]; float dd;
#pragma unroll
        for (int s = 0; s < 4; ++s) { Pf[s] = (bf16x8){0, 0, 0, 0, 0, 0, 0, 0}; Uf[s] = (v2u){0u, 0u}; }
        G3_LOAD_A(0); if (role == 0) G3_LOAD_U(0); G3_LOAD_PK(0);
#pragma unroll 1
        for (int n = 0; n < 64; ++n) {
            const size_t row0_ = (size_t)b * SEQ + (size_t)n * 64; const int nn = (n + 1 < 64) ? n + 1 : n;
            f32x16 acc_ = {};
#pragma unroll
            for (int s = 0; s < 8; ++s) acc_ = MFMA32(Af[s], *(const LAS bf16x8*)(sRd + 16 * s), acc_);
            G3_LOAD_A(nn);
            if (role == 0) {
#pragma unroll
                for (int q = 0; q < 4; ++q) { v2u w_;
                    w_.x = pk2(bflo(Uf[q].x) - acc_[4 * q], bfhi(Uf[q].x) - acc_[4 * q + 1]); w_.y = pk2(bflo(Uf[q].y) - acc_[4 * q + 2], bfhi(Uf[q].y) - acc_[4 * q + 3]);
                    *(LAS v2u*)(vWr + 8 * q) = w_; }
                G3_LOAD_U(nn);
            }
            WG_BAR();
            bf16x8 Vf_[4];
#pragma unroll
            for (int s = 0; s < 4; ++s) Vf_[s] = *(const LAS bf16x8*)(vRd + 16 * s);
            if (role == 1) {
#pragma unroll
                for (int s = 0; s < 4; ++s) acc_ = MFMA32(Pf[s], Vf_[s], acc_);
#pragma unroll
                for (int rr = 0; rr < 16; ++rr) oBase[(row0_ + 32 * a + (rr & 3) + 8 * (rr >> 2) + 4 * hi) * oPitch] = (bf16)f2bf(acc_[rr]);
            }
            Sacc = Sacc * dd;
#pragma unroll
            for (int s = 0; s < 4; ++s) Sacc = MFMA32(Kf[s], Vf_[s], Sacc);
            G3_LOAD_PK(nn);
#pragma unroll
            for (int q = 0; q < 4; ++q) { v2u w_; w_.x = pk2(Sacc[4 * q], Sacc[4 * q + 1]); w_.y = pk2(Sacc[4 * q + 2], Sacc[4 * q + 3]); *(LAS v2u*)(sWr + 8 * q) = w_; }
            WG_BAR();
        }
#undef G3_LOAD_A
#undef G3_LOAD_U
#undef G3_LOAD_PK
        VM_WAIT(); __syncthreads();
    }
}

__device__ __forceinline__ void gdn_gate_phase(bf16* p, const float* norm_w, int gw, int NGW, int lane, bf16* oalt = nullptr) {
    for (int m = gw; m < MROWS; m += NGW) {
        bf16* orow = p + (size_t)m * GDN_MAIN + 4096; const bf16* zrow = p + (size_t)m * GDN_MAIN + 6144;
#pragma unroll
        for (int it = 0; it < 4; ++it) { const int col = it * 512 + lane * 8;
            const v4u ov = *(const v4u*)(orow + col), zv = *(const v4u*)(zrow + col);
            float o[8] = {bflo(ov.x), bfhi(ov.x), bflo(ov.y), bfhi(ov.y), bflo(ov.z), bfhi(ov.z), bflo(ov.w), bfhi(ov.w)};
            float z[8] = {bflo(zv.x), bfhi(zv.x), bflo(zv.y), bfhi(zv.y), bflo(zv.z), bfhi(zv.z), bflo(zv.w), bfhi(zv.w)};
            float s = 0.f;
#pragma unroll
            for (int c = 0; c < 8; ++c) s += o[c] * o[c];
            s = sum16(s); const float rs = __builtin_amdgcn_rsqf(s * (1.f / HD) + GDN_EPS);
            const f32x4 wa = *(const f32x4*)(norm_w + (col & 127)), wb = *(const f32x4*)(norm_w + (col & 127) + 4);
#pragma unroll
            for (int c = 0; c < 8; ++c) o[c] = o[c] * rs * (c < 4 ? wa[c] : wb[c - 4]) * silu_f(z[c]);
            v4u w; w.x = pk2(o[0], o[1]); w.y = pk2(o[2], o[3]); w.z = pk2(o[4], o[5]); w.w = pk2(o[6], o[7]); *(v4u*)((oalt ? oalt + (size_t)m * DMODEL : orow) + col) = w; }
    }
}

__device__ __forceinline__ void diff_combine_phase(const bf16* o0, const bf16* o1, bf16* og, const float* lam_params  , const float* subln_w, float lambda_init, int gw, int NGW, int lane) {
    const float e1 = wave_sum(lam_params[lane] * lam_params[64 + lane]), e2 = wave_sum(lam_params[128 + lane] * lam_params[192 + lane]);
    const float lam = __expf(e1) - __expf(e2) + lambda_init, post = 1.f - lambda_init;
    for (int m = gw; m < MROWS; m += NGW) {
#pragma unroll
        for (int it = 0; it < 4; ++it) { const int col = it * 512 + lane * 8; const size_t off = (size_t)m * DMODEL + col;
            const v4u av = *(const v4u*)(o0 + off), bv = *(const v4u*)(o1 + off);
            float d[8] = {bflo(av.x) - lam * bflo(bv.x), bfhi(av.x) - lam * bfhi(bv.x), bflo(av.y) - lam * bflo(bv.y), bfhi(av.y) - lam * bfhi(bv.y),
                          bflo(av.z) - lam * bflo(bv.z), bfhi(av.z) - lam * bfhi(bv.z), bflo(av.w) - lam * bflo(bv.w), bfhi(av.w) - lam * bfhi(bv.w)};
            float s = 0.f;
#pragma unroll
            for (int c = 0; c < 8; ++c) s += d[c] * d[c];
            s = sum16(s); const float rs = post * __builtin_amdgcn_rsqf(s * (1.f / HD) + SUBLN_EPS);
            const f32x4 wa = *(const f32x4*)(subln_w + (col & 127)), wb = *(const f32x4*)(subln_w + (col & 127) + 4);
#pragma unroll
            for (int c = 0; c < 8; ++c) d[c] = d[c] * rs * (c < 4 ? wa[c] : wb[c - 4]);
            v4u w; w.x = pk2(d[0], d[1]); w.y = pk2(d[2], d[3]); w.z = pk2(d[4], d[5]); w.w = pk2(d[6], d[7]); *(v4u*)(og + off) = w; }
    }
}
#ifndef PG8_SP2
#define PG8_SP2 true
#endif
#ifndef PG8_ALIGN
#define PG8_ALIGN true
#endif
#ifndef EN_P0
#define EN_P0 1
#endif
#ifndef EN_G1
#define EN_G1 1
#endif
#ifndef EN_G2
#define EN_G2 1
#endif
#ifndef EN_G3
#define EN_G3 1
#endif
#ifndef EN_G4
#define EN_G4 1
#endif
#ifndef EN_G5
#define EN_G5 1
#endif
#ifndef EN_G6
#define EN_G6 1
#endif
#ifndef EN_G7
#define EN_G7 1
#endif
#ifndef EN_G8
#define EN_G8 1
#endif
#ifndef EN_G9
#define EN_G9 1
#endif
#ifndef EN_D1
#define EN_D1 1
#endif
#ifndef EN_D2
#define EN_D2 1
#endif
#ifndef EN_D3
#define EN_D3 1
#endif
#ifndef EN_D4
#define EN_D4 1
#endif
#ifndef EN_D5
#define EN_D5 1
#endif
#ifndef EN_D6U
#define EN_D6U 1
#endif
#ifndef EN_D6D
#define EN_D6D 1
#endif
#ifndef EN_D7
#define EN_D7 1
#endif
#ifndef REP_P0
#define REP_P0 1
#endif
#ifndef REP_G1
#define REP_G1 1
#endif
#ifndef REP_G2
#define REP_G2 1
#endif
#ifndef REP_G3
#define REP_G3 1
#endif
#ifndef REP_G4
#define REP_G4 1
#endif
#ifndef REP_G5
#define REP_G5 1
#endif
#ifndef REP_G6
#define REP_G6 1
#endif
#ifndef REP_G7
#define REP_G7 1
#endif
#ifndef REP_G8
#define REP_G8 1
#endif
#ifndef REP_G9
#define REP_G9 1
#endif
#ifndef REP_D1
#define REP_D1 1
#endif
#ifndef REP_D2
#define REP_D2 1
#endif
#ifndef REP_D3
#define REP_D3 1
#endif
#ifndef REP_D4
#define REP_D4 1
#endif
#ifndef REP_D5
#define REP_D5 1
#endif
#ifndef REP_D6U
#define REP_D6U 1
#endif
#ifndef REP_D6D
#define REP_D6D 1
#endif
#ifndef REP_D7
#define REP_D7 1
#endif
#ifndef PROBE_NOSTORE
#define PROBE_NOSTORE 0
#endif
struct Args { const float* in[16]; float* out; unsigned char* ws; int ph_lo, ph_hi; };
__global__ void __launch_bounds__(NWAVES * 64, 2) yoco_fwd(Args args) {
    extern __shared__ __attribute__((aligned(16))) unsigned char lds_raw[];
    LAS unsigned char* lds = (LAS unsigned char*)lds_raw;
    volatile LAS unsigned* MISC = (volatile LAS unsigned*)(lds + MISC_OFF);
    const int tid = threadIdx.x, lane = tid & 63, wave = __builtin_amdgcn_readfirstlane(tid >> 6);
    const int G = gridDim.x, bx = blockIdx.x, vcu = (G % 8 == 0) ? (bx % 8) * (G / 8) + bx / 8 : bx;
    const int gw = vcu * NWAVES + wave, NGW = G * NWAVES, gtid = vcu * NWAVES * 64 + tid, NGT = G * NWAVES * 64;
    const float* ln_g = args.in[14]; const float* ln_b = args.in[15];
    for (int u = tid; u < (LDS_BYTES - LDSCTL_OFF) / 4; u += NWAVES * 64) ((LAS unsigned*)(lds + LDSCTL_OFF))[u] = 0u;
    __syncthreads();
    XcdBarrier bar; bar.bar = (unsigned*)(args.ws + WS_CTL) + CW_BAR; bar.x = 0; bar.st = nullptr;
    if (!MK_PER_PHASE) bar = xcd_barrier_post((unsigned*)(args.ws + WS_CTL) + CW_BAR, MISC + 8);
    const int lo = args.ph_lo, hi = args.ph_hi;
#define IN(k) (lo <= (k) && (k) < hi)
#define FRESH_LANE() int ln_ = lane; asm volatile("" : "+v"(ln_)); unsigned char* ws_ = args.ws; asm volatile("" : "+s"(ws_)); int gw_ = gw, vcu_ = vcu, bx_ = bx; asm volatile("" : "+s"(gw_), "+s"(vcu_), "+s"(bx_))
#define x_in         (args.in[0])
#define gdn_w_in     (args.in[1])
#define gdn_conv_w   (args.in[2])
#define gdn_a_log    (args.in[3])
#define gdn_dt_bias  (args.in[4])
#define gdn_norm_w   (args.in[5])
#define gdn_w_out    (args.in[6])
#define diff_w_q     (args.in[7])
#define diff_lambda  (args.in[8])
#define diff_subln_w (args.in[9])
#define diff_w_o     (args.in[10])
#define shared_w_kv  (args.in[11])
#define mlp_w_up     (args.in[12])
#define mlp_w_down   (args.in[13])
#define ones  ((float*)(ws_ + WS_ONES))
#define zeros ((float*)(ws_ + WS_ZEROS))
#define mu    ((float*)(ws_ + WS_MU))
#define rstd  ((float*)(ws_ + WS_RSTD))
#define beta  ((float*)(ws_ + WS_BETA))
#define gdec  ((float*)(ws_ + WS_G))
#define halo  ((bf16*)(ws_ + WS_HALO))
#define WA    ((bf16*)(ws_ + WS_WA))
#define WB    ((bf16*)(ws_ + WS_WB))
#define attnb ((bf16*)(ws_ + WS_ATTN))
#define XB    ((bf16*)(ws_ + WS_XB))
#define Y     ((float*)(ws_ + WS_Y))
#define R1    ((bf16*)(ws_ + WS_R1))
#define Kb    (R1)
#define Vb    (R1 + QTR / 2)
#define Qb    (R1 + 2 * (QTR / 2))
#define O0    (R1 + 3 * (QTR / 2))
#define O1    (XB)
#define HID   (Qb)
#define SEAM(k) do { if (!MK_PER_PHASE && (k) + 1 < hi) xcd_barrier(bar); } while (0)

    for (int rep_ = 0; rep_ < REP_P0; ++rep_) if (EN_P0 && IN(0)) { FRESH_LANE();
        for (int i = gtid; i < DMODEL; i += NGT) { ones[i] = 1.f; zeros[i] = 0.f; }
        for (int i = gtid; i < MROWS; i += NGT) { mu[i] = 0.f; rstd[i] = 1.f; }
        for (int m = gw_; m < MROWS; m += NGW) row_to_bf16(x_in + (size_t)m * DMODEL, XB + (size_t)m * DMODEL, ln_);
        convert_w(lds, gw_, NGW, wave, ln_, gdn_w_in, DMODEL, GDN_PROJ, 0, GDN_PROJ, WA, 0);
        SEAM(0);
    }
    for (int l = 0; l < 2; ++l) {
        const int pb = 1 + 9 * l;
        for (int rep_ = 0; rep_ < REP_G1; ++rep_) if (EN_G1 && IN(pb + 0)) { FRESH_LANE();
            pg8::Gemm g{XB, WA, MROWS, GDN_MAIN, DMODEL, DMODEL}; pg8::StaticOrder S; S.init(MROWS, GDN_MAIN, G, bx_);
            pg8::EpiStore<0> E{R1, GDN_MAIN, 0, 0, -1, 1.f, halo};
            pg8::gemm_phase<pg8::EpiStore<0>, pg8::StaticOrder, PG8_ALIGN, PG8_SP2>(lds + RING_OFF, g, S, E);
            ba_proj(XB, WA, gdn_a_log + l * 16, gdn_dt_bias + l * 16, beta, gdec, gw_, NGW, ln_);
            SEAM(pb + 0);
        }
        for (int rep_ = 0; rep_ < REP_G2; ++rep_) if (EN_G2 && IN(pb + 1)) { FRESH_LANE(); gdn_chunk_phase(lds, R1, halo, beta, gdec, XB, attnb, gdn_conv_w + (size_t)l * 4 * CONVC, vcu_, G, (rep_ + 1 < REP_G2) ? (bf16*)args.out : nullptr); SEAM(pb + 1); }
        for (int rep_ = 0; rep_ < REP_G3; ++rep_) if (EN_G3 && IN(pb + 2)) { FRESH_LANE(); gdn_scan_phase(lds, R1, XB, attnb, gdec, vcu_, G, (rep_ + 1 < REP_G3) ? (bf16*)args.out : nullptr); SEAM(pb + 2); }
        for (int rep_ = 0; rep_ < REP_G4; ++rep_) if (EN_G4 && IN(pb + 3)) { FRESH_LANE();
            gdn_gate_phase(R1, gdn_norm_w + l * HD, gw_, NGW, ln_, (rep_ + 1 < REP_G4) ? (bf16*)args.out : nullptr);
            convert_w(lds, gw_, NGW, wave, ln_, gdn_w_out + (size_t)l * DMODEL * DMODEL, DMODEL, DMODEL, 0, DMODEL, WA, 0);
            convert_w(lds, gw_, NGW, wave, ln_, mlp_w_up + (size_t)l * DMODEL * DFF, DMODEL, DFF, 0, DFF, WB, 0);
            SEAM(pb + 3);
        }
        for (int rep_ = 0; rep_ < REP_G5; ++rep_) if (EN_G5 && IN(pb + 4)) { FRESH_LANE();
            pg8::Gemm g{R1 + 4096, WA, MROWS, DMODEL, DMODEL, GDN_MAIN}; pg8::StaticOrder S; S.init(MROWS, DMODEL, G, bx_);
            const float* yin = (l == 0) ? x_in : Y; const float* xg = (l == 0) ? ones : ln_g + (size_t)((l - 1) * 2 + 1) * DMODEL; const float* xbt = (l == 0) ? zeros : ln_b + (size_t)((l - 1) * 2 + 1) * DMODEL;
            pg8::EpiResid E{yin, (rep_ + 1 < REP_G5) ? args.out : Y, mu, rstd, xg, xbt, DMODEL, ALPHA_RES};
            pg8::gemm_phase<pg8::EpiResid, pg8::StaticOrder, PG8_ALIGN, PG8_SP2>(lds + RING_OFF, g, S, E);
            SEAM(pb + 4);
        }
        const float* g1 = ln_g + (size_t)(l * 2) * DMODEL; const float* b1 = ln_b + (size_t)(l * 2) * DMODEL;
        for (int rep_ = 0; rep_ < REP_G6; ++rep_) if (EN_G6 && IN(pb + 5)) { FRESH_LANE();
            ln_pass(Y, g1, b1, mu, rstd, XB, nullptr, gw_, NGW, ln_);
            convert_w(lds, gw_, NGW, wave, ln_, mlp_w_down + (size_t)l * DFF * DMODEL, DFF, DMODEL, 0, DMODEL, WA, 0);
            SEAM(pb + 5);
        }
        for (int rep_ = 0; rep_ < REP_G7; ++rep_) if (EN_G7 && IN(pb + 6)) { FRESH_LANE();
            pg8::Gemm g{XB, WB, MROWS, DFF, DMODEL, DMODEL}; pg8::StaticOrder S; S.init(MROWS, DFF, G, bx_);
            pg8::EpiStore<1> E{R1, DFF, 0, 0, -1, 1.f, nullptr};
            pg8::gemm_phase<pg8::EpiStore<1>, pg8::StaticOrder, PG8_ALIGN, PG8_SP2>(lds + RING_OFF, g, S, E);
            SEAM(pb + 6);
        }
        for (int rep_ = 0; rep_ < REP_G8; ++rep_) if (EN_G8 && IN(pb + 7)) { FRESH_LANE();
            pg8::Gemm g{R1, WA, MROWS, DMODEL, DFF, DFF}; pg8::StaticOrder S; S.init(MROWS, DMODEL, G, bx_);
            pg8::EpiResid E{Y, (rep_ + 1 < REP_G8) ? args.out : Y, mu, rstd, g1, b1, DMODEL, ALPHA_RES};
            pg8::gemm_phase<pg8::EpiResid, pg8::StaticOrder, PG8_ALIGN, PG8_SP2>(lds + RING_OFF, g, S, E);
            SEAM(pb + 7);
        }
        for (int rep_ = 0; rep_ < REP_G9; ++rep_) if (EN_G9 && IN(pb + 8)) { FRESH_LANE();
            const float* g2 = ln_g + (size_t)(l * 2 + 1) * DMODEL; const float* b2 = ln_b + (size_t)(l * 2 + 1) * DMODEL;
            ln_pass(Y, g2, b2, mu, rstd, XB, nullptr, gw_, NGW, ln_);
            if (l == 0) convert_w(lds, gw_, NGW, wave, ln_, gdn_w_in + (size_t)DMODEL * GDN_PROJ, DMODEL, GDN_PROJ, 0, GDN_PROJ, WA, 0);
            else { convert_w(lds, gw_, NGW, wave, ln_, shared_w_kv, DMODEL, 2 * DMODEL, 0, 2 * DMODEL, WA, 0);
                   convert_w(lds, gw_, NGW, wave, ln_, diff_w_q, DMODEL, DMODEL, 0, DMODEL, WA, 2 * DMODEL); }
            SEAM(pb + 8);
        }
    }
    for (int j = 0; j < 2; ++j) {
        const int pb = 19 + 10 * j, L = 2 + j;
        const float* xg = ln_g + (size_t)((L - 1) * 2 + 1) * DMODEL; const float* xbt = ln_b + (size_t)((L - 1) * 2 + 1) * DMODEL;
        for (int rep_ = 0; rep_ < REP_D1; ++rep_) if (EN_D1 && IN(pb + 0)) { FRESH_LANE();
            const int N = (j == 0) ? 3 * DMODEL : DMODEL;
            pg8::Gemm g{XB, WA, MROWS, N, DMODEL, DMODEL}; pg8::StaticOrder S; S.init(MROWS, N, G, bx_);
            pg8::EpiStore<0> E{(j == 0) ? Kb : Qb, DMODEL, (j == 0) ? DMODEL : 0, QTR / 2, (j == 0) ? 2 : 0, attn_body::C2, nullptr};
            pg8::gemm_phase<pg8::EpiStore<0>, pg8::StaticOrder, PG8_ALIGN, PG8_SP2>(lds + RING_OFF, g, S, E);
            SEAM(pb + 0);
        }
        for (int rep_ = 0; rep_ < REP_D2; ++rep_) if (EN_D2 && IN(pb + 1)) { FRESH_LANE();
            const attn_body::AttnTensors AT{(const attn_body::bf16*)Qb, (const attn_body::bf16*)Kb, (const attn_body::bf16*)Vb, (attn_body::bf16*)O0, (attn_body::bf16*)O1};
            const attn_body::StaticOrder S(G, bx_);
            attn_body::attn_phase<attn_body::StaticOrder>((char*)lds_raw + RING_OFF, AT, S);
            SEAM(pb + 1);
        }
        for (int rep_ = 0; rep_ < REP_D3; ++rep_) if (EN_D3 && IN(pb + 2)) { FRESH_LANE();
            const float lambda_init = 0.8f - 0.6f * expf(-0.3f * (float)L);
            diff_combine_phase(O0, O1, Qb, diff_lambda + (size_t)j * 256, diff_subln_w + j * HD, lambda_init, gw_, NGW, ln_);
            convert_w(lds, gw_, NGW, wave, ln_, diff_w_o + (size_t)j * DMODEL * DMODEL, DMODEL, DMODEL, 0, DMODEL, WB, 0);
            convert_w(lds, gw_, NGW, wave, ln_, mlp_w_up + (size_t)L * DMODEL * DFF, DMODEL, DFF, 0, DFF, WA, 0);
            SEAM(pb + 2);
        }
        for (int rep_ = 0; rep_ < REP_D4; ++rep_) if (EN_D4 && IN(pb + 3)) { FRESH_LANE();
            pg8::Gemm g{Qb, WB, MROWS, DMODEL, DMODEL, DMODEL}; pg8::StaticOrder S; S.init(MROWS, DMODEL, G, bx_);
            pg8::EpiResid E{Y, (rep_ + 1 < REP_D4) ? args.out : Y, mu, rstd, xg, xbt, DMODEL, ALPHA_RES};
            pg8::gemm_phase<pg8::EpiResid, pg8::StaticOrder, PG8_ALIGN, PG8_SP2>(lds + RING_OFF, g, S, E);
            SEAM(pb + 3);
        }
        const float* g1 = ln_g + (size_t)(L * 2) * DMODEL; const float* b1 = ln_b + (size_t)(L * 2) * DMODEL;
        for (int rep_ = 0; rep_ < REP_D5; ++rep_) if (EN_D5 && IN(pb + 4)) { FRESH_LANE();
            ln_pass(Y, g1, b1, mu, rstd, XB, nullptr, gw_, NGW, ln_);
            convert_w(lds, gw_, NGW, wave, ln_, mlp_w_down + (size_t)L * DFF * DMODEL, DFF, DMODEL, 0, DMODEL, WB, 0);
            SEAM(pb + 4);
        }
        for (int hf = 0; hf < 2; ++hf) {
            const size_t roff = (size_t)hf * (MROWS / 2);
            for (int rep_ = 0; rep_ < REP_D6U; ++rep_) if (EN_D6U && IN(pb + 5 + 2 * hf)) { FRESH_LANE();
                pg8::Gemm g{XB + roff * DMODEL, WA, MROWS / 2, DFF, DMODEL, DMODEL}; pg8::StaticOrder S; S.init(MROWS / 2, DFF, G, bx_);
                pg8::EpiStore<1> E{(PROBE_NOSTORE && rep_ + 1 < REP_D6U) ? (bf16*)nullptr : HID, DFF, 0, 0, -1, 1.f, nullptr};
                pg8::gemm_phase<pg8::EpiStore<1>, pg8::StaticOrder, PG8_ALIGN, PG8_SP2>(lds + RING_OFF, g, S, E);
                SEAM(pb + 5 + 2 * hf);
            }
            for (int rep_ = 0; rep_ < REP_D6D; ++rep_) if (EN_D6D && IN(pb + 6 + 2 * hf)) { FRESH_LANE();
                pg8::Gemm g{HID, WB, MROWS / 2, DMODEL, DFF, DFF}; pg8::StaticOrder S; S.init(MROWS / 2, DMODEL, G, bx_);
                pg8::EpiResid E{Y + roff * DMODEL, ((rep_ + 1 < REP_D6D) ? args.out : Y) + roff * DMODEL, mu + roff, rstd + roff, g1, b1, DMODEL, ALPHA_RES};
                pg8::gemm_phase<pg8::EpiResid, pg8::StaticOrder, PG8_ALIGN, PG8_SP2>(lds + RING_OFF, g, S, E);
                SEAM(pb + 6 + 2 * hf);
            }
        }
        for (int rep_ = 0; rep_ < REP_D7; ++rep_) if (EN_D7 && IN(pb + 9)) { FRESH_LANE();
            const float* g2 = ln_g + (size_t)(L * 2 + 1) * DMODEL; const float* b2 = ln_b + (size_t)(L * 2 + 1) * DMODEL;
            if (j == 0) { ln_pass(Y, g2, b2, mu, rstd, XB, nullptr, gw_, NGW, ln_);
                          convert_w(lds, gw_, NGW, wave, ln_, diff_w_q + (size_t)DMODEL * DMODEL, DMODEL, DMODEL, 0, DMODEL, WA, 0); }
            else { ln_pass(Y, g2, b2, mu, rstd, nullptr, args.out, gw_, NGW, ln_); }
            SEAM(pb + 9);
        }
    }
#undef IN
#undef SEAM
}

extern "C" void kernel_launch(void* const* d_in, const int* in_sizes, int n_in, void* d_out, int out_size, void* d_ws, size_t ws_size, hipStream_t stream) {
    static int grid = 0;
    if (grid == 0) {
        if (n_in != 16 || in_sizes[0] != MROWS * DMODEL || out_size != MROWS * DMODEL || ws_size < WS_END) { fprintf(stderr, "kernel_launch: unexpected shapes / workspace (n_in %d, ws %zu < %zu); nothing launched\n", n_in, ws_size, (size_t)WS_END); grid = -1; return; }
        int dev = 0, cus = 0, per_cu = 0;
        if (hipGetDevice(&dev) != hipSuccess || hipDeviceGetAttribute(&cus, hipDeviceAttributeMultiprocessorCount, dev) != hipSuccess) { grid = -1; return; }
        if (hipFuncSetAttribute((const void*)yoco_fwd, hipFuncAttributeMaxDynamicSharedMemorySize, LDS_BYTES) != hipSuccess) { fprintf(stderr, "kernel_launch: hipFuncSetAttribute failed\n"); grid = -1; return; }
        if (hipOccupancyMaxActiveBlocksPerMultiprocessor(&per_cu, (const void*)yoco_fwd, NWAVES * 64, LDS_BYTES) != hipSuccess || per_cu < 1)
            fprintf(stderr, "kernel_launch: note: occupancy query reports %d workgroups per CU\n", per_cu);
        (void)hipGetLastError();
        grid = cus;
    }
    if (grid < 0) return;
    if (hipMemsetAsync((char*)d_ws + WS_CTL, 0, CTL_ZERO_BYTES, stream) != hipSuccess) return;
    Args a{};
    for (int i = 0; i < 16; ++i) a.in[i] = (const float*)d_in[i];
    a.out = (float*)d_out; a.ws = (unsigned char*)d_ws;
#if MK_PER_PHASE
    for (int k = 0; k < N_PHASES; ++k) { a.ph_lo = k; a.ph_hi = k + 1; hipLaunchKernelGGL(yoco_fwd, dim3(grid), dim3(NWAVES * 64), LDS_BYTES, stream, a); }
#else
    a.ph_lo = 0; a.ph_hi = N_PHASES;
    hipLaunchKernelGGL(yoco_fwd, dim3(grid), dim3(NWAVES * 64), LDS_BYTES, stream, a);
#endif
    const hipError_t le = hipPeekAtLastError();
    if (le != hipSuccess) fprintf(stderr, "kernel_launch: launch failed: %s\n", hipGetErrorName(le));
}
```

Baseline: 17.19 ms.

## Fuse differential attention pair and sub-LN combine into one attention unit

The attention kernel now handles both query components of a head in one workgroup. Waves split into two components by four row blocks, with 128-row query blocks and 128-wide V tiles, so each K/V tile loaded into LDS is shared by both components. The lambda subtraction and per-head RMS sub-LN are applied in the store epilogue, and the result is written straight into Qb. This removes the separate O0/O1 buffers and the diff_combine phase with its extra global round-trip. It also drops the running-max-in-accumulator (negm) trick in favour of subtracting mhat inside exp, doubles the output accumulators and LDS slot size, and adds disabled probe macros in the GDN kernel.

```diff
diff --git a/kernel.hip b/kernel.hip
--- a/kernel.hip
+++ b/kernel.hip
@@ -196,16 +196,14 @@
 #undef PG8_SCHED
 }
 }
-#include <hip/hip_bf16.h>
-namespace attn_body {
+namespace dattn {
 using bf16=__hip_bfloat16;
 using bf16x8=__attribute__((ext_vector_type(8)))short;
 using s16x4=__attribute__((ext_vector_type(4)))short;
 using f32x16=__attribute__((ext_vector_type(16)))float;
 using u32x4=__attribute__((ext_vector_type(4)))unsigned;
-constexpr int BATCH=8,SEQ=4096,D=64,DM=2048;
-constexpr int NW=8,QBLK=32,QB=QBLK*NW,KVBLK=64,NQB=SEQ/QB;
-constexpr int ATTN_PITCH=DM, ATTN_UNIT_ROWS=QB;
+constexpr int SEQ=4096,DM=2048,HDV=128;
+constexpr int NW=8,QBLK=32,QB=128,KVBLK=64,NQB=SEQ/QB;
 __device__ __forceinline__ int crow(int r,int hi){return (r&3)+8*(r>>2)+4*hi;}
 #define SBAR() __builtin_amdgcn_sched_barrier(0)
 __device__ __forceinline__ void cmask(f32x16&p0,f32x16&p1,int jb,int qrel,int hi){
@@ -213,10 +211,9 @@
   #pragma unroll
   for(int r=0;r<16;++r){int kv=kb+(r&3)+8*(r>>2); if(kv>qrel)p0[r]=NEG; if(kv+32>qrel)p1[r]=NEG;}
 }
-
-constexpr int NSLOT=3, SLOTB=8192;
-constexpr int LDS_K=0, LDS_V=NSLOT*SLOTB, LDS_WS=2*NSLOT*SLOTB, LDS_OST=LDS_WS+NW*64*4, LDS_BYTES=LDS_OST+NW*4096;
 constexpr float C2=0.125f*1.4426950408889634f;
+constexpr int NSLOT=3, SLOTB=16384;
+constexpr int LDS_K=0, LDS_V=NSLOT*SLOTB, LDS_WS=2*NSLOT*SLOTB, LDS_BYTES=LDS_WS+NW*64*4;
 __device__ __forceinline__ void glds16(const void*gsrc,unsigned lds_dst){unsigned keep;
   asm volatile("s_mov_b32 %0, m0\n\ts_mov_b32 m0, %2\n\ts_nop 0\n\tglobal_load_lds_dwordx4 %1, off\n\ts_mov_b32 m0, %0":"=&s"(keep):"v"(gsrc),"s"(lds_dst):"memory");}
 __device__ __forceinline__ float max3f(float a,float b,float c){float r;asm("v_max3_f32 %0, %1, %2, %3":"=v"(r):"v"(a),"v"(b),"v"(c));return r;}
@@ -226,9 +223,9 @@
 typedef float f32x2_t __attribute__((ext_vector_type(2))); typedef __bf16 bf16x2_t __attribute__((ext_vector_type(2)));
 __device__ __forceinline__ unsigned cvtpk_s(float lo,float hi){f32x2_t v={lo,hi};bf16x2_t b=__builtin_convertvector(v,bf16x2_t);return __builtin_bit_cast(unsigned,b);}
 #define WAIT_BAR(N) asm volatile("s_waitcnt vmcnt(" #N ") lgkmcnt(0)\n\ts_barrier":::"memory")
-
-__device__ __forceinline__ void qkt(f32x16&p0,f32x16&p1,const char*Kslot,const bf16x8*qr,const f32x16&negm,int r32,int hi){
-  const char*kb=Kslot+hi*1024+r32*16;
+typedef __attribute__((address_space(3))) const char* lds_cptr;
+typedef short v4i16_t __attribute__((ext_vector_type(4)));
+__device__ __forceinline__ void qkt(f32x16&p0,f32x16&p1,const char*kb,const bf16x8*qr){ const f32x16 negm=f32x16{};
   #pragma unroll
   for(int d0=0;d0<4;++d0){
     const bf16x8 b0=*reinterpret_cast<const bf16x8*>(kb+d0*2048);
@@ -236,8 +233,6 @@
     if(d0==0){p0=__builtin_amdgcn_mfma_f32_32x32x16_bf16(b0,qr[0],negm,0,0,0);p1=__builtin_amdgcn_mfma_f32_32x32x16_bf16(b1,qr[0],negm,0,0,0);}
     else{p0=__builtin_amdgcn_mfma_f32_32x32x16_bf16(b0,qr[d0],p0,0,0,0);p1=__builtin_amdgcn_mfma_f32_32x32x16_bf16(b1,qr[d0],p1,0,0,0);}}
 }
-typedef __attribute__((address_space(3))) const char* lds_cptr;
-typedef short v4i16_t __attribute__((ext_vector_type(4)));
 __device__ __forceinline__ void kload8(bf16x8*kf,lds_cptr kp){
   kf[0]=*(const __attribute__((address_space(3))) bf16x8*)(kp);      kf[1]=*(const __attribute__((address_space(3))) bf16x8*)(kp+512);
   kf[2]=*(const __attribute__((address_space(3))) bf16x8*)(kp+2048); kf[3]=*(const __attribute__((address_space(3))) bf16x8*)(kp+2560);
@@ -256,7 +251,7 @@
 }
 __device__ __forceinline__ void pv(f32x16*o,int vb,bf16x8 pa0,bf16x8 pa1,bf16x8 pa2,bf16x8 pa3){
   #pragma unroll
-  for(int d0=0;d0<2;++d0){s16x4 lo[4],hi[4];
+  for(int d0=0;d0<4;++d0){s16x4 lo[4],hi[4];
     #pragma unroll
     for(int ks=0;ks<4;++ks){
       asm volatile("ds_read_b64_tr_b16 %0,%1 offset:%c2":"=&v"(lo[ks]):"v"(vb),"i"(d0*4096+ks*1024):"memory");
@@ -271,107 +266,103 @@
   }
 }
 
-#ifndef ATTN_STORE16
-#define ATTN_STORE16(p,v) (*(u32x4*)(p)=(v))
-#endif
-template<int THRL> __device__ __forceinline__ void attn_unit(int b,int qkcol,int vcol,int ocol,int qb,const bf16*Q,const bf16*__restrict__ K,const bf16*__restrict__ V,bf16*O,char*shm){
+struct Params { const bf16* Q; const bf16* K; const bf16* V; bf16* O; const float* subln_w; float lam, post; };
+template<int THRL> __device__ __forceinline__ void unit(int b,int h,int qb,const Params&P,char*shm){
   int tid_=threadIdx.x; asm volatile("":"+v"(tid_));
   const int tid=tid_,lane=tid&63,r32=lane&31,hi=lane>>5; const int wid=__builtin_amdgcn_readfirstlane(tid>>6);
+  const int cmp=wid&1,rbk=wid>>1;
   const long rowbase=(long)b*SEQ; const int q0=qb*QB;
-  const bf16*Qw=Q+(rowbase+q0+wid*QBLK)*DM+qkcol;
-  const bf16*Kh=K+rowbase*DM+qkcol,*Vh=V+rowbase*DM+vcol;
+  const bf16*Qw=P.Q+(rowbase+q0+rbk*QBLK)*DM+h*HDV+cmp*64;
+  const bf16*Kh=P.K+rowbase*DM+h*HDV,*Vh=P.V+rowbase*DM+h*HDV;
   const unsigned lds0=(unsigned)(uintptr_t)shm;
   float*wsf=(float*)(shm+LDS_WS)+wid*64;
   const bf16*ksrc=Kh+(long)lane*DM+wid*8;
   const bf16*vsrc=Vh+(long)(16*(wid&3)+(lane>>2))*DM+(wid>>2)*32+(lane&3)*8;
   const unsigned kdst=lds0+LDS_K+wid*1024, vdst=lds0+LDS_V+wid*1024;
-  #define DMA_K(t,slot) glds16(ksrc+(long)(t)*KVBLK*DM,(unsigned)__builtin_amdgcn_readfirstlane(kdst+(slot)))
-  #define DMA_V(t,slot) glds16(vsrc+(long)(t)*KVBLK*DM,(unsigned)__builtin_amdgcn_readfirstlane(vdst+(slot)))
+  #define DMA_K(t,slot) do{ glds16(ksrc+(long)(t)*KVBLK*DM,(unsigned)__builtin_amdgcn_readfirstlane(kdst+(slot))); glds16(ksrc+(long)(t)*KVBLK*DM+64,(unsigned)__builtin_amdgcn_readfirstlane(kdst+(slot)+8192)); }while(0)
+  #define DMA_V(t,slot) do{ glds16(vsrc+(long)(t)*KVBLK*DM,(unsigned)__builtin_amdgcn_readfirstlane(vdst+(slot))); glds16(vsrc+(long)(t)*KVBLK*DM+64,(unsigned)__builtin_amdgcn_readfirstlane(vdst+(slot)+8192)); }while(0)
   const int vb0=(int)(lds0+LDS_V)+((lane>>4)&1)*32+(lane&3)*8+(4*hi+((lane&15)>>2))*64;
-  const char*Kbase=shm+LDS_K; bf16x8 kf[8];
-  const lds_cptr shm3=(lds_cptr)shm; const lds_cptr kp0=shm3+LDS_K+hi*1024+r32*16; const lds_cptr vp0=shm3+LDS_V+((lane>>4)&1)*32+(lane&3)*8+(4*hi+((lane&15)>>2))*64;
+  bf16x8 kf[8];
+  const lds_cptr shm3=(lds_cptr)shm; const lds_cptr kp0=shm3+LDS_K+(cmp*8+hi)*1024+r32*16; const lds_cptr vp0=shm3+LDS_V+((lane>>4)&1)*32+(lane&3)*8+(4*hi+((lane&15)>>2))*64;
+  const char*Kbase=shm+LDS_K+(cmp*8+hi)*1024+r32*16;
   const int NT=(q0+QB)/KVBLK;
   DMA_K(0,0);DMA_V(0,0);DMA_K(1,SLOTB);
   bf16x8 qr[4];
   #pragma unroll
   for(int d0=0;d0<4;++d0)qr[d0]=*reinterpret_cast<const bf16x8*>(&Qw[(long)r32*DM+d0*16+hi*8]);
-  float mhat=0.f,l_reg=0.f;f32x16 o[2];o[0]=f32x16{};o[1]=f32x16{};f32x16 negm=f32x16{};asm volatile("":"+v"(negm));
-  const int qrel=wid*QBLK+r32;
-  #define CMASK(P0,P1,t) do{int jb_=(t)-(NT-4); if(jb_>=0)cmask(P0,P1,jb_,qrel,hi);}while(0)
+  float mhat=0.f,l_reg=0.f;f32x16 o[4];o[0]=f32x16{};o[1]=f32x16{};o[2]=f32x16{};o[3]=f32x16{};const f32x16 zero16=f32x16{};
+  const int qrel=rbk*QBLK+r32;
+  #define CMASK(P0,P1,t) do{int jb_=(t)-(NT-2); if(jb_>=0)cmask(P0,P1,jb_,qrel,hi);}while(0)
   bool resc=false;
   #define START(P0,P1) do{ const float rm=rowmax(P0,P1); resc=false; \
     { const float dl=rm; mhat=fadd_s(mhat,dl); \
-      _Pragma("unroll") for(int r=0;r<16;++r){P0[r]=fsub_s(P0[r],dl);P1[r]=fsub_s(P1[r],dl);} \
-      _Pragma("unroll") for(int r=0;r<16;++r)negm[r]=-mhat; asm volatile("":"+v"(negm)); } \
+      _Pragma("unroll") for(int r=0;r<16;++r){P0[r]=fsub_s(P0[r],dl);P1[r]=fsub_s(P1[r],dl);} } \
     _Pragma("unroll") for(int r=0;r<16;++r)P0[r]=__builtin_amdgcn_exp2f(P0[r]); }while(0)
   #define RESC() do{ if(resc){ asm volatile("s_waitcnt lgkmcnt(0)":::"memory"); \
-      _Pragma("unroll") for(int d_=0;d_<2;++d_) _Pragma("unroll") for(int r=0;r<16;++r)o[d_][r]*=wsf[crow(r,hi)]; } }while(0)
+      _Pragma("unroll") for(int d_=0;d_<4;++d_) _Pragma("unroll") for(int r=0;r<16;++r)o[d_][r]*=wsf[crow(r,hi)]; } }while(0)
   f32x16 pA0,pA1,pB0,pB1;
   int sl_prev=0,sl_cur=0,sl_next=SLOTB;
   #define ROT() do{sl_prev=sl_cur;sl_cur=sl_next;sl_next=(sl_next==(NSLOT-1)*SLOTB)?0:sl_next+SLOTB;}while(0)
   DMA_K(2,2*SLOTB);
-  WAIT_BAR(3);
-  qkt(pA0,pA1,Kbase,qr,negm,r32,hi);asm volatile("s_nop 15\n\ts_nop 7":"+v"(pA0),"+v"(pA1));CMASK(pA0,pA1,0);
+  WAIT_BAR(6);
+  qkt(pA0,pA1,Kbase,qr);asm volatile("s_nop 15\n\ts_nop 7":"+v"(pA0),"+v"(pA1));CMASK(pA0,pA1,0);
   START(pA0,pA1);
   _Pragma("unroll") for(int r=0;r<16;++r)pA1[r]=__builtin_amdgcn_exp2f(pA1[r]);
   WAIT_BAR(0);
   DMA_K(3,0);DMA_V(1,SLOTB);
   ROT();
   kload8(kf,kp0+sl_cur);
-  WAIT_BAR(2);
-  s16x4 vlo[8],vhi[8]; u32x4 pw0,pw1,pw2,pw3;
+  if(NT>2){WAIT_BAR(4);}else{WAIT_BAR(0);}
+  s16x4 vlo[4],vhi[4]; u32x4 pw0,pw1,pw2,pw3;
   #define PKW(P,B) cvtpk_s(P[B],P[B+1])
   #define PAF(k) __builtin_bit_cast(bf16x8,pw##k)
   #define VFR(i) (bf16x8){vlo[i][0],vlo[i][1],vlo[i][2],vlo[i][3],vhi[i][0],vhi[i][1],vhi[i][2],vhi[i][3]}
   #define PIN(x) asm volatile("":"+v"(x))
   #define MX3(a,b,c) __builtin_fmaxf(__builtin_fmaxf((a),(b)),(c))
   #define GAPA(MF,A0,A1,A2,A3,W0,W1,PW) do{ MF; sacc+=A0; sacc+=A1; sacc+=A2; sacc+=A3; PIN(sacc); W0; W1; PIN(PW); SBAR(); }while(0)
-  #define EX(v) __builtin_amdgcn_exp2f(v)
-  #define GAPB(MF,X,B) do{ MF; X[B]=EX(X[B]); X[B+1]=EX(X[B+1]); X[B+2]=EX(X[B+2]); X[B+3]=EX(X[B+3]); PIN(X); SBAR(); }while(0)
-  #define VRD(i) do{ vlo[i]=vtr(vp_+(((i)>>2)*4096+((i)&3)*1024)); vhi[i]=vtr(vp_+(((i)>>2)*4096+((i)&3)*1024+512)); }while(0)
+  #define EX(v) __builtin_amdgcn_exp2f((v)-mhat)
+  #define VOFF(f) ((((f)&3)*4096)+(((f)>>2)*1024))
+  #define VRD(i,f) do{ vlo[i]=vtr(vp_+VOFF(f)); vhi[i]=vtr(vp_+VOFF(f)+512); }while(0)
+  #define GAPB(MF,X,B) do{ MF; X[B]=EX(X[B]); X[B+1]=EX(X[B+1]); PIN(X); SBAR(); }while(0)
+  #define GAPBV(MF,X,B,i,f) do{ MF; X[B]=EX(X[B]); X[B+1]=EX(X[B+1]); PIN(X); VRD(i,f); SBAR(); }while(0)
   #define KRD(G,j) do{ if(G){ kload2(kf,kp0+sl_next,j); SBAR(); } }while(0)
+  #define PVM(d,k,i) o[d]=__builtin_amdgcn_mfma_f32_32x32x16_bf16(PAF(k),VFR(i),o[d],0,0,0)
   #define STEP(C0,C1,P0,P1,t,GK,GV,GL) do{ SBAR(); \
     const lds_cptr vp_=vp0+sl_prev; \
-    VRD(0); SBAR(); float sacc=(P0[0]+P0[1]); \
-    GAPA(C0=__builtin_amdgcn_mfma_f32_32x32x16_bf16(kf[0],qr[0],negm,0,0,0), P0[2],P0[3],P0[4],P0[5],     pw0[0]=PKW(P0,0), pw0[1]=PKW(P0,2), pw0); \
-    VRD(4); SBAR(); GAPA(C1=__builtin_amdgcn_mfma_f32_32x32x16_bf16(kf[1],qr[0],negm,0,0,0), P0[6],P0[7],P0[8],P0[9],     pw0[2]=PKW(P0,4), pw0[3]=PKW(P0,6), pw0); \
-    VRD(1); SBAR(); GAPA(C0=__builtin_amdgcn_mfma_f32_32x32x16_bf16(kf[2],qr[1],C0,0,0,0),   P0[10],P0[11],P0[12],P0[13], pw1[0]=PKW(P0,8), pw1[1]=PKW(P0,10), pw1); \
-    VRD(5); SBAR(); GAPA(C1=__builtin_amdgcn_mfma_f32_32x32x16_bf16(kf[3],qr[1],C1,0,0,0),   P0[14],P0[15],P1[0],P1[1],   pw1[2]=PKW(P0,12),pw1[3]=PKW(P0,14), pw1); \
-    VRD(2); SBAR(); GAPA(C0=__builtin_amdgcn_mfma_f32_32x32x16_bf16(kf[4],qr[2],C0,0,0,0),   P1[2],P1[3],P1[4],P1[5],     pw2[0]=PKW(P1,0), pw2[1]=PKW(P1,2), pw2); \
-    VRD(6); SBAR(); GAPA(C1=__builtin_amdgcn_mfma_f32_32x32x16_bf16(kf[5],qr[2],C1,0,0,0),   P1[6],P1[7],P1[8],P1[9],     pw2[2]=PKW(P1,4), pw2[3]=PKW(P1,6), pw2); \
-    VRD(3); SBAR(); GAPA(C0=__builtin_amdgcn_mfma_f32_32x32x16_bf16(kf[6],qr[3],C0,0,0,0),   P1[10],P1[11],P1[12],P1[13], pw3[0]=PKW(P1,8), pw3[1]=PKW(P1,10), pw3); \
-    VRD(7); SBAR(); GAPA(C1=__builtin_amdgcn_mfma_f32_32x32x16_bf16(kf[7],qr[3],C1,0,0,0),   P1[14],P1[15],0.f,0.f,       pw3[2]=PKW(P1,12),pw3[3]=PKW(P1,14), pw3); \
+    float sacc=(P0[0]+P0[1]); \
+    GAPA(C0=__builtin_amdgcn_mfma_f32_32x32x16_bf16(kf[0],qr[0],zero16,0,0,0), P0[2],P0[3],P0[4],P0[5],     pw0[0]=PKW(P0,0), pw0[1]=PKW(P0,2), pw0); \
+    GAPA(C1=__builtin_amdgcn_mfma_f32_32x32x16_bf16(kf[1],qr[0],zero16,0,0,0), P0[6],P0[7],P0[8],P0[9],     pw0[2]=PKW(P0,4), pw0[3]=PKW(P0,6), pw0); \
+    GAPA(C0=__builtin_amdgcn_mfma_f32_32x32x16_bf16(kf[2],qr[1],C0,0,0,0),   P0[10],P0[11],P0[12],P0[13], pw1[0]=PKW(P0,8), pw1[1]=PKW(P0,10), pw1); \
+    GAPA(C1=__builtin_amdgcn_mfma_f32_32x32x16_bf16(kf[3],qr[1],C1,0,0,0),   P0[14],P0[15],P1[0],P1[1],   pw1[2]=PKW(P0,12),pw1[3]=PKW(P0,14), pw1); \
+    VRD(0,0); SBAR(); GAPA(C0=__builtin_amdgcn_mfma_f32_32x32x16_bf16(kf[4],qr[2],C0,0,0,0),   P1[2],P1[3],P1[4],P1[5],     pw2[0]=PKW(P1,0), pw2[1]=PKW(P1,2), pw2); \
+    VRD(1,1); SBAR(); GAPA(C1=__builtin_amdgcn_mfma_f32_32x32x16_bf16(kf[5],qr[2],C1,0,0,0),   P1[6],P1[7],P1[8],P1[9],     pw2[2]=PKW(P1,4), pw2[3]=PKW(P1,6), pw2); \
+    VRD(2,2); SBAR(); GAPA(C0=__builtin_amdgcn_mfma_f32_32x32x16_bf16(kf[6],qr[3],C0,0,0,0),   P1[10],P1[11],P1[12],P1[13], pw3[0]=PKW(P1,8), pw3[1]=PKW(P1,10), pw3); \
+    VRD(3,3); SBAR(); GAPA(C1=__builtin_amdgcn_mfma_f32_32x32x16_bf16(kf[7],qr[3],C1,0,0,0),   P1[14],P1[15],0.f,0.f,       pw3[2]=PKW(P1,12),pw3[3]=PKW(P1,14), pw3); \
     l_reg+=sacc; \
     if(GK){DMA_K((t)+3,sl_cur);} if(GV){DMA_V((t)+1,sl_next);} \
     CMASK(C0,C1,t); \
     { float a=MX3(C0[0],C0[1],C1[0]),b=MX3(C0[2],C0[3],C1[1]); a=MX3(a,C1[2],C1[3]); \
       _Pragma("unroll") for(int r=4;r<16;r+=4){a=MX3(a,C0[r],C0[r+1]);b=MX3(b,C0[r+2],C0[r+3]);a=MX3(a,C1[r],C1[r+1]);b=MX3(b,C1[r+2],C1[r+3]);} \
       float rm=__builtin_fmaxf(a,b); { auto rr=__builtin_amdgcn_permlane32_swap(__float_as_uint(rm),__float_as_uint(rm),false,false); rm=__builtin_fmaxf(__uint_as_float(rr[0]),__uint_as_float(rr[1])); } \
-      resc=false; \
+      rm-=mhat; resc=false; \
       if(__builtin_expect(__any(rm>(float)THRL),0)){ const float dl=__builtin_fmaxf(rm,0.f); mhat+=dl; \
-        _Pragma("unroll") for(int r=0;r<16;++r){C0[r]-=dl;C1[r]-=dl;} \
-        _Pragma("unroll") for(int r=0;r<16;++r)negm[r]=-mhat; asm volatile("":"+v"(negm)); \
         const float f=__builtin_amdgcn_exp2f(-dl); l_reg*=f; if(hi==0)wsf[r32]=f; resc=true; } } \
     SBAR(); \
-    GAPB(o[0]=__builtin_amdgcn_mfma_f32_32x32x16_bf16(PAF(0),VFR(0),o[0],0,0,0), C0,0); \
-    GAPB(o[1]=__builtin_amdgcn_mfma_f32_32x32x16_bf16(PAF(0),VFR(4),o[1],0,0,0), C0,4); \
-    KRD(GL,0); GAPB(o[0]=__builtin_amdgcn_mfma_f32_32x32x16_bf16(PAF(1),VFR(1),o[0],0,0,0), C0,8); \
-    KRD(GL,1); GAPB(o[1]=__builtin_amdgcn_mfma_f32_32x32x16_bf16(PAF(1),VFR(5),o[1],0,0,0), C0,12); \
-    KRD(GL,2); GAPB(o[0]=__builtin_amdgcn_mfma_f32_32x32x16_bf16(PAF(2),VFR(2),o[0],0,0,0), C1,0); \
-    KRD(GL,3); GAPB(o[1]=__builtin_amdgcn_mfma_f32_32x32x16_bf16(PAF(2),VFR(6),o[1],0,0,0), C1,4); \
-    GAPB(o[0]=__builtin_amdgcn_mfma_f32_32x32x16_bf16(PAF(3),VFR(3),o[0],0,0,0), C1,8); \
-    GAPB(o[1]=__builtin_amdgcn_mfma_f32_32x32x16_bf16(PAF(3),VFR(7),o[1],0,0,0), C1,12); \
+    GAPBV(PVM(0,0,0),C0,0, 0,4);  GAPBV(PVM(1,0,1),C0,2, 1,5);  GAPBV(PVM(2,0,2),C0,4, 2,6);  GAPBV(PVM(3,0,3),C0,6, 3,7); \
+    GAPBV(PVM(0,1,0),C0,8, 0,8);  GAPBV(PVM(1,1,1),C0,10,1,9);  GAPBV(PVM(2,1,2),C0,12,2,10); GAPBV(PVM(3,1,3),C0,14,3,11); \
+    KRD(GL,0); GAPBV(PVM(0,2,0),C1,0, 0,12); KRD(GL,1); GAPBV(PVM(1,2,1),C1,2, 1,13); KRD(GL,2); GAPBV(PVM(2,2,2),C1,4, 2,14); KRD(GL,3); GAPBV(PVM(3,2,3),C1,6, 3,15); \
+    GAPB(PVM(0,3,0),C1,8); GAPB(PVM(1,3,1),C1,10); GAPB(PVM(2,3,2),C1,12); GAPB(PVM(3,3,3),C1,14); \
     }while(0)
   int t=1;
   #undef CMASK
   #define CMASK(P0,P1,t) do{}while(0)
-  for(;t+5<NT;t+=2){
-    STEP(pB0,pB1,pA0,pA1,t,true,true,true);     WAIT_BAR(2); RESC(); ROT();
-    STEP(pA0,pA1,pB0,pB1,t+1,true,true,true);   WAIT_BAR(2); RESC(); ROT();
+  for(;t+3<NT;t+=2){
+    STEP(pB0,pB1,pA0,pA1,t,true,true,true);     WAIT_BAR(4); RESC(); ROT();
+    STEP(pA0,pA1,pB0,pB1,t+1,true,true,true);   WAIT_BAR(4); RESC(); ROT();
   }
   #undef CMASK
-  #define CMASK(P0,P1,t) do{int jb_=(t)-(NT-4); if(jb_>=0)cmask(P0,P1,jb_,qrel,hi);}while(0)
-  #define ENDW(tt) do{ if((tt)+3<NT){WAIT_BAR(2);} else if((tt)+2<NT){WAIT_BAR(1);} else {WAIT_BAR(0);} }while(0)
+  #define CMASK(P0,P1,t) do{int jb_=(t)-(NT-2); if(jb_>=0)cmask(P0,P1,jb_,qrel,hi);}while(0)
+  #define ENDW(tt) do{ if((tt)+3<NT){WAIT_BAR(4);} else if((tt)+2<NT){WAIT_BAR(2);} else {WAIT_BAR(0);} }while(0)
   for(;t+1<NT;t+=2){
     STEP(pB0,pB1,pA0,pA1,t,(t+3<NT),(t+1<NT),(t+1<NT));       ENDW(t);   RESC(); ROT();
     STEP(pA0,pA1,pB0,pB1,t+1,(t+4<NT),(t+2<NT),(t+2<NT));     ENDW(t+1); RESC(); ROT();
@@ -387,9 +378,12 @@
   #undef MX3
   #undef GAPA
   #undef GAPB
+  #undef GAPBV
   #undef EX
+  #undef VOFF
   #undef VRD
   #undef KRD
+  #undef PVM
   #undef STEP
   #undef ENDW
   {auto rr=__builtin_amdgcn_permlane32_swap(__float_as_uint(l_reg),__float_as_uint(l_reg),false,false);l_reg=__uint_as_float(rr[0])+__uint_as_float(rr[1]);}
@@ -397,15 +391,30 @@
   float rli[16];
   #pragma unroll
   for(int r=0;r<16;++r)rli[r]=__builtin_amdgcn_rcpf(wsf[32+crow(r,hi)]);
-  bf16*Ow=O+(rowbase+q0+wid*QBLK)*DM+ocol;
-  { bf16*stg=(bf16*)(shm+LDS_OST)+wid*2048;
+  asm volatile("s_waitcnt lgkmcnt(0)\n\ts_barrier":::"memory");
+  { bf16*stg=(bf16*)(shm)+wid*4096;
     #pragma unroll
     for(int r=0;r<16;++r){const int orow=crow(r,hi);
       #pragma unroll
-      for(int d0=0;d0<2;++d0)stg[orow*64+d0*32+r32]=__float2bfloat16(o[d0][r]*rli[r]);}
-    asm volatile("s_waitcnt lgkmcnt(0)":::"memory");
+      for(int d0=0;d0<4;++d0)stg[orow*128+d0*32+r32]=__float2bfloat16(o[d0][r]*rli[r]);} }
+  asm volatile("s_waitcnt lgkmcnt(0)\n\ts_barrier":::"memory");
+  { const bf16*s0=(const bf16*)(shm)+(wid&~1)*4096; const bf16*s1=s0+4096;
+    bf16*Ow=P.O+(rowbase+q0+rbk*QBLK)*DM+h*HDV; const int ch=lane&15;
+    const float4 wa=*(const float4*)(P.subln_w+ch*8), wb=*(const float4*)(P.subln_w+ch*8+4);
     #pragma unroll
-    for(int i=0;i<4;++i){const int row=i*8+(lane>>3),ch=lane&7; const u32x4 v=*(const u32x4*)(stg+row*64+ch*8); ATTN_STORE16(Ow+(long)row*DM+ch*8,v);} }
+    for(int i=0;i<4;++i){ const int row=16*cmp+4*i+(lane>>4);
+      const u32x4 a=*(const u32x4*)(s0+row*128+ch*8), bq=*(const u32x4*)(s1+row*128+ch*8);
+      float d[8];
+      #pragma unroll
+      for(int k=0;k<4;++k){ const unsigned ua=a[k],ub=bq[k];
+        d[2*k]=__uint_as_float(ua<<16)-P.lam*__uint_as_float(ub<<16); d[2*k+1]=__uint_as_float(ua&0xffff0000u)-P.lam*__uint_as_float(ub&0xffff0000u); }
+      float s=0.f;
+      #pragma unroll
+      for(int k=0;k<8;++k)s+=d[k]*d[k];
+      s+=__shfl_xor(s,1);s+=__shfl_xor(s,2);s+=__shfl_xor(s,4);s+=__shfl_xor(s,8);
+      const float rs=P.post*__builtin_amdgcn_rsqf(s*(1.f/128.f)+1e-5f);
+      u32x4 w; w[0]=cvtpk_s(d[0]*rs*wa.x,d[1]*rs*wa.y); w[1]=cvtpk_s(d[2]*rs*wa.z,d[3]*rs*wa.w); w[2]=cvtpk_s(d[4]*rs*wb.x,d[5]*rs*wb.y); w[3]=cvtpk_s(d[6]*rs*wb.z,d[7]*rs*wb.w);
+      *(u32x4*)(Ow+(long)row*DM+ch*8)=w; } }
   asm volatile("s_waitcnt lgkmcnt(0)\n\ts_barrier":::"memory");
   #undef DMA_K
   #undef DMA_V
@@ -415,24 +424,14 @@
   #undef ROT
 }
 constexpr int ATTN_LDS_BYTES=LDS_BYTES;
-struct AttnTensors { const bf16* Q; const bf16* K; const bf16* V; bf16* O0; bf16* O1; };
-struct AttnUnit { int b, h, c, e, qb; };
-struct StaticOrder {
-  int vcu, G;
-  __device__ __forceinline__ explicit StaticOrder(int grid,int block):vcu((grid%8==0)?(block%8)*(grid/8)+block/8:block),G(grid){}
-  __device__ __forceinline__ bool next(int i,AttnUnit&u)const{ const int per=32; const int trip=vcu+(i/per)*G; if(trip>=BATCH*16*2)return false; const int j=i%per;
-    u.b=trip>>5; u.h=(trip>>1)&15; u.c=trip&1; u.e=j>>4; u.qb=15-(j&15); return true; }
-  __device__ __forceinline__ void a_ready(const AttnUnit&)const{}
-  __device__ __forceinline__ void done(const AttnUnit&)const{}
-};
-template<class Sched,int THRL=8> __device__ __forceinline__ void attn_phase(char*lds,const AttnTensors&T,const Sched&S){
-  AttnUnit u;
-  for(int i=0;S.next(i,u);++i){ S.a_ready(u); attn_unit<THRL>(u.b,u.h*128+u.c*64,u.h*128+u.e*64,u.h*128+u.e*64,u.qb,T.Q,T.K,T.V,u.c?T.O1:T.O0,lds); S.done(u); }
+template<int THRL=8> __device__ __forceinline__ void phase(char*lds,const Params&P,int grid,int block){
+  const int vcu=(grid%8==0)?(block%8)*(grid/8)+block/8:block;
+  for(int v=vcu;v<256;v+=grid){ const int bh=v>>1,p=v&1;
+    for(int i=0;i<16;++i){ const int s=2*(i>>1)+p; const int qb=(i&1)?31-s:s; unit<THRL>(bh>>4,bh&15,qb,P,lds); } }
 }
 #undef SBAR
 #undef WAIT_BAR
 }
-
 constexpr int NWAVES = 8;
 #ifndef MK_PER_PHASE
 #define MK_PER_PHASE 0
@@ -654,6 +653,9 @@
     }
 }
 
+#ifndef PROBE_G2_NOSCAT
+#define PROBE_G2_NOSCAT 0
+#endif
 typedef short bf16x4 __attribute__((ext_vector_type(4)));
 #define MFMA16K16(a, b, c) __builtin_amdgcn_mfma_f32_16x16x16bf16_1k((a), (b), (c), 0, 0, 0)
 constexpr int G2_TS = 136;
@@ -734,7 +736,7 @@
 #pragma unroll
             for (int r = 0; r < 16; ++r) { const int i = 32 * rb + (r & 3) + 8 * (r >> 2) + 4 * hi; const float gi = gcs[i];
                 if (isA) { const float d = (i > j) ? __expf(gi - gj) : 0.f; const float a = (i > j) ? bts[i] * acc[r] * d : 0.f; As[i * G2_AS + j] = a; An[i * G2_ANS + j] = (bf16)f2bf(-a); }
-                else { const float d = (i >= j) ? __expf(gi - gj) : 0.f; at[i * 64 + j] = (bf16)f2bf((i >= j) ? acc[r] * d : 0.f); } }
+                else { const float d = (i >= j) ? __expf(gi - gj) : 0.f; const bf16 av = (bf16)f2bf((i >= j) ? acc[r] * d : 0.f); if (!(PROBE_G2_NOSCAT && palt)) at[i * 64 + j] = av; else asm volatile("" :: "v"(av)); } }
         }
         __syncthreads();
         if (wid == 0) {
@@ -765,7 +767,7 @@
                 for (int q = 0; q < 4; ++q) { float v[8];
 #pragma unroll
                     for (int k = 0; k < 8; ++k) { const int tk = 32 * th + 8 * q + k; v[k] = bf2f(Ks[tk * G2_TS + dk]) * __expf(gl - gcs[tk]); }
-                    v4u w; w.x = pk2(v[0], v[1]); w.y = pk2(v[2], v[3]); w.z = pk2(v[4], v[5]); w.w = pk2(v[6], v[7]); *(v4u*)(dst + 8 * q) = w; } }
+                    v4u w; w.x = pk2(v[0], v[1]); w.y = pk2(v[2], v[3]); w.z = pk2(v[4], v[5]); w.w = pk2(v[6], v[7]); if (!(PROBE_G2_NOSCAT && palt)) *(v4u*)(dst + 8 * q) = w; else asm volatile("" :: "v"(w)); } }
         }
         __syncthreads();
         {
@@ -800,7 +802,7 @@
                 const f32x4 y3 = MFMA16K16(Tq[3], pack4(c3), z4); const bf16x4 y3b = pack4(y3);
                 if (!isK) {
                     bf16* dst = G2_ST((row0 + (cc & 63)) * GDN_MAIN + 4096 + h * HD + (cc >> 6) * 64 + 4 * q);
-                    *(bf16x4*)(dst) = y0b; *(bf16x4*)(dst + 16) = y1b; *(bf16x4*)(dst + 32) = y2b; *(bf16x4*)(dst + 48) = y3b;
+                    if (!(PROBE_G2_NOSCAT && palt)) { *(bf16x4*)(dst) = y0b; *(bf16x4*)(dst + 16) = y1b; *(bf16x4*)(dst + 32) = y2b; *(bf16x4*)(dst + 48) = y3b; } else asm volatile("" :: "v"(y0b), "v"(y1b), "v"(y2b), "v"(y3b));
                 } else {
 #pragma unroll
                     for (int r = 0; r < 4; ++r) { Ws[(4 * q + r) * G2_TS + cc] = (bf16)y0b[r]; Ws[(16 + 4 * q + r) * G2_TS + cc] = (bf16)y1b[r]; Ws[(32 + 4 * q + r) * G2_TS + cc] = (bf16)y2b[r]; Ws[(48 + 4 * q + r) * G2_TS + cc] = (bf16)y3b[r]; }
@@ -1157,22 +1159,19 @@
         for (int rep_ = 0; rep_ < REP_D1; ++rep_) if (EN_D1 && IN(pb + 0)) { FRESH_LANE();
             const int N = (j == 0) ? 3 * DMODEL : DMODEL;
             pg8::Gemm g{XB, WA, MROWS, N, DMODEL, DMODEL}; pg8::StaticOrder S; S.init(MROWS, N, G, bx_);
-            pg8::EpiStore<0> E{(j == 0) ? Kb : Qb, DMODEL, (j == 0) ? DMODEL : 0, QTR / 2, (j == 0) ? 2 : 0, attn_body::C2, nullptr};
+            pg8::EpiStore<0> E{(j == 0) ? Kb : Qb, DMODEL, (j == 0) ? DMODEL : 0, QTR / 2, (j == 0) ? 2 : 0, dattn::C2, nullptr};
             pg8::gemm_phase<pg8::EpiStore<0>, pg8::StaticOrder, PG8_ALIGN, PG8_SP2>(lds + RING_OFF, g, S, E);
             SEAM(pb + 0);
         }
         for (int rep_ = 0; rep_ < REP_D2; ++rep_) if (EN_D2 && IN(pb + 1)) { FRESH_LANE();
-            const attn_body::AttnTensors AT{(const attn_body::bf16*)Qb, (const attn_body::bf16*)Kb, (const attn_body::bf16*)Vb, (attn_body::bf16*)O0, (attn_body::bf16*)O1};
-            const attn_body::StaticOrder S(G, bx_);
-            attn_body::attn_phase<attn_body::StaticOrder>((char*)lds_raw + RING_OFF, AT, S);
-            SEAM(pb + 1);
-        }
-        for (int rep_ = 0; rep_ < REP_D3; ++rep_) if (EN_D3 && IN(pb + 2)) { FRESH_LANE();
             const float lambda_init = 0.8f - 0.6f * expf(-0.3f * (float)L);
-            diff_combine_phase(O0, O1, Qb, diff_lambda + (size_t)j * 256, diff_subln_w + j * HD, lambda_init, gw_, NGW, ln_);
+            const float* lp = diff_lambda + (size_t)j * 256;
+            const float e1 = wave_sum(lp[ln_] * lp[64 + ln_]), e2 = wave_sum(lp[128 + ln_] * lp[192 + ln_]);
+            const dattn::Params AP{(const dattn::bf16*)Qb, (const dattn::bf16*)Kb, (const dattn::bf16*)Vb, (dattn::bf16*)Qb, diff_subln_w + j * HD, __expf(e1) - __expf(e2) + lambda_init, 1.f - lambda_init};
+            dattn::phase<8>((char*)lds_raw + RING_OFF, AP, G, bx_);
             convert_w(lds, gw_, NGW, wave, ln_, diff_w_o + (size_t)j * DMODEL * DMODEL, DMODEL, DMODEL, 0, DMODEL, WB, 0);
             convert_w(lds, gw_, NGW, wave, ln_, mlp_w_up + (size_t)L * DMODEL * DFF, DMODEL, DFF, 0, DFF, WA, 0);
-            SEAM(pb + 2);
+            SEAM(pb + 1);
         }
         for (int rep_ = 0; rep_ < REP_D4; ++rep_) if (EN_D4 && IN(pb + 3)) { FRESH_LANE();
             pg8::Gemm g{Qb, WB, MROWS, DMODEL, DMODEL, DMODEL}; pg8::StaticOrder S; S.init(MROWS, DMODEL, G, bx_);
```

Measured after the change: 16.25 ms. -5.4%, faster.
